# Optimization experiments

Hardware: AMD Instinct MI355X
Metric: run time of the kernel (lower is better)

The kernel has to match this reference:

```python
"""One inference step of a 1-layer hybrid decoder trunk with parallel head groups (Hymba-style).

Each layer: a single combined input projection whose columns are split between a Mamba-2 SSD
head group and a Gated DeltaNet head group; both read the same input. Each group has its own causal
depthwise conv, its own chunked causal scan and its own SiLU-gated RMSNorm. Outputs are concatenated
over head groups into ONE output projection, followed by the DeepNorm post-norm
x <- LayerNorm(ALPHA * x + out).

Inputs:
  x_prompt        (BATCH, SEQ, D_MODEL)        new sequences, positions 0..SEQ-1
  x_sample        (DEC_BATCH, DEC_SEQ, D_MODEL) new tokens at positions PAST_LEN..PAST_LEN+DEC_SEQ-1
  state_ssd       (DEPTH, DEC_BATCH, SSD_HEADS, SSD_HEAD_DIM, SSD_STATE)   SSD recurrent state
  state_ssd_conv  (DEPTH, DEC_BATCH, CONV_K-1, SSD_CONV_DIM)               last raw x/B/C rows
  state_gdn       (DEPTH, DEC_BATCH, GDN_HEADS, GDN_HEAD_DIM, GDN_HEAD_DIM) delta-rule state (k x v)
  state_gdn_conv  (DEPTH, DEC_BATCH, CONV_K-1, GDN_CONV_DIM)               last raw q/k/v rows
  weights (leading DEPTH axis).
Returns the tuple
  (y_prompt (BATCH,SEQ,D_MODEL), y_sample (DEC_BATCH,DEC_SEQ,D_MODEL),
   new_state_ssd_prompt (DEPTH,BATCH,SSD_HEADS,SSD_HEAD_DIM,SSD_STATE),
   new_state_ssd_conv_prompt (DEPTH,BATCH,CONV_K-1,SSD_CONV_DIM),
   new_state_gdn_prompt (DEPTH,BATCH,GDN_HEADS,GDN_HEAD_DIM,GDN_HEAD_DIM),
   new_state_gdn_conv_prompt (DEPTH,BATCH,CONV_K-1,GDN_CONV_DIM),
   new_state_ssd_sample, new_state_ssd_conv_sample, new_state_gdn_sample, new_state_gdn_conv_sample
   (same layouts with DEC_BATCH)).
"""
import math
import jax, jax.numpy as jnp
from jax import lax

D_MODEL = 4096
BATCH = 4
SEQ = 2048
DEPTH = 1
DEC_BATCH = 128
DEC_SEQ = 1

MIX_WIDTH = 2 * D_MODEL
SSD_WIDTH = MIX_WIDTH // 2
GDN_WIDTH = MIX_WIDTH - SSD_WIDTH
SSD_HEAD_DIM = 64
SSD_HEADS = SSD_WIDTH // SSD_HEAD_DIM
SSD_GROUPS = 8
SSD_HPG = SSD_HEADS // SSD_GROUPS
SSD_STATE = 128
SSD_CONV_DIM = SSD_WIDTH + 2 * SSD_GROUPS * SSD_STATE
GDN_HEAD_DIM = 128
GDN_HEADS = GDN_WIDTH // GDN_HEAD_DIM
GDN_QK_WIDTH = GDN_HEADS * GDN_HEAD_DIM
GDN_CONV_DIM = 2 * GDN_QK_WIDTH + GDN_WIDTH
CONV_K = 4
CHUNK = 64
D_IN_PROJ = SSD_WIDTH + SSD_CONV_DIM + SSD_HEADS + GDN_CONV_DIM + GDN_WIDTH + 2 * GDN_HEADS
ALPHA = (2 * DEPTH) ** 0.25
DEEPNORM_BETA = (8 * DEPTH) ** -0.25
NORM_EPS = 1e-6


def _split_points():
    sizes = [SSD_WIDTH, SSD_CONV_DIM, SSD_HEADS, GDN_CONV_DIM, GDN_WIDTH, GDN_HEADS, GDN_HEADS]
    pts, acc = [], 0
    for s in sizes[:-1]:
        acc += s
        pts.append(acc)
    return pts


def _causal_conv_silu(u, prev, w, b):
    L = u.shape[1]
    full = jnp.concatenate([prev.astype(u.dtype), u], axis=1)
    acc = full[:, 0:L] * w[0]
    for j in range(1, CONV_K):
        acc = acc + full[:, j:j + L] * w[j]
    if b is not None:
        acc = acc + b
    return jax.nn.silu(acc), full[:, L:]


def _to_chunks(a, q, nc):
    pad = nc * q - a.shape[1]
    a = jnp.pad(a, [(0, 0), (0, pad)] + [(0, 0)] * (a.ndim - 2))
    a = a.reshape((a.shape[0], nc, q) + a.shape[2:])
    return jnp.moveaxis(a, 1, 0)


def _from_chunks(ys, L):
    ys = jnp.moveaxis(ys, 0, 1)
    return ys.reshape((ys.shape[0], -1) + ys.shape[3:])[:, :L]


def _ssd_scan(xdt, dA, Bm, Cm, h0):
    L = xdt.shape[1]
    q = min(CHUNK, L)
    nc = -(-L // q)
    tri = jnp.tril(jnp.ones((q, q), bool))[None, :, :, None, None]

    def step(h, inp):
        xdt_c, dA_c, B_c, C_c = inp
        cum = jnp.cumsum(dA_c, axis=1)
        decay = jnp.exp(jnp.where(tri, cum[:, :, None] - cum[:, None, :], -jnp.inf))
        cb = jnp.einsum('btgn,bsgn->btsg', C_c, B_c)
        y = jnp.einsum('btsg,btsgh,bsghp->btghp', cb, decay, xdt_c)
        y = y + jnp.einsum('btgn,bghpn->btghp', C_c, h) * jnp.exp(cum)[..., None]
        last = cum[:, -1]
        w_s = jnp.exp(last[:, None] - cum)
        h = h * jnp.exp(last)[..., None, None] + jnp.einsum('bsgn,bsgh,bsghp->bghpn', B_c, w_s, xdt_c)
        return h, y

    hT, ys = lax.scan(step, h0, (_to_chunks(xdt, q, nc), _to_chunks(dA, q, nc),
                                 _to_chunks(Bm, q, nc), _to_chunks(Cm, q, nc)))
    return _from_chunks(ys, L), hT


def _gdn_scan(qh, kh, vh, g, beta, S0):
    L = qh.shape[1]
    q = min(CHUNK, L)
    nc = -(-L // q)
    tri = jnp.tril(jnp.ones((q, q), bool))
    tri_strict = jnp.tril(jnp.ones((q, q), bool), -1)
    eye = jnp.eye(q, dtype=jnp.float32)

    def step(S, inp):
        q_c, k_c, v_c, g_c, b_c = inp
        cum = jnp.cumsum(g_c, axis=1)
        cum_h = jnp.moveaxis(cum, 1, 2)
        b_h = jnp.moveaxis(b_c, 1, 2)
        decay = jnp.exp(jnp.where(tri, cum_h[..., :, None] - cum_h[..., None, :], -jnp.inf))
        kk = jnp.einsum('bthd,bshd->bhts', k_c, k_c)
        M = jnp.where(tri_strict, kk * decay * b_h[..., :, None], 0.0) + eye
        v_beta = jnp.einsum('bthd,bth->bhtd', v_c, b_c)
        k_beta = jnp.einsum('bthd,bth->bhtd', k_c, b_c * jnp.exp(cum))
        U = lax.linalg.triangular_solve(M, v_beta, left_side=True, lower=True)
        W = lax.linalg.triangular_solve(M, k_beta, left_side=True, lower=True)
        v_new = U - jnp.einsum('bhtk,bhkv->bhtv', W, S)
        qk = jnp.einsum('bthd,bshd->bhts', q_c, k_c) * decay
        o = (jnp.einsum('bthk,bhkv->bthv', q_c * jnp.exp(cum)[..., None], S)
             + jnp.einsum('bhts,bhsv->bthv', qk, v_new))
        last = cum_h[..., -1]
        S = (S * jnp.exp(last)[..., None, None]
             + jnp.einsum('bshk,bhs,bhsv->bhkv', k_c, jnp.exp(last[..., None] - cum_h), v_new))
        return S, o

    ST, os_ = lax.scan(step, S0, (_to_chunks(qh, q, nc), _to_chunks(kh, q, nc), _to_chunks(vh, q, nc),
                                  _to_chunks(g, q, nc), _to_chunks(beta, q, nc)))
    return _from_chunks(os_, L), ST


def _rms(x):
    return x * lax.rsqrt(jnp.mean(x * x, axis=-1, keepdims=True) + NORM_EPS)


def _l2norm(x):
    return x * lax.rsqrt(jnp.sum(x * x, axis=-1, keepdims=True) + NORM_EPS)


def _layernorm(x, g, b):
    xf = x.astype(jnp.float32)
    mu = jnp.mean(xf, axis=-1, keepdims=True)
    xc = xf - mu
    var = jnp.mean(xc * xc, axis=-1, keepdims=True)
    return (xc * lax.rsqrt(var + 1e-5) * g + b).astype(x.dtype)


def _layer(x, h_ssd, conv_ssd, s_gdn, conv_gdn, w_in, ssd_conv_w, ssd_conv_b, ssd_dt_bias, ssd_a_log,
           ssd_d, ssd_norm_w, gdn_conv_w, gdn_dt_bias, gdn_a_log, gdn_norm_w, w_out, ln_g, ln_b):
    f32 = jnp.float32
    Bsz, L, _ = x.shape
    proj = x @ w_in
    z_s, xbc, dt_raw, qkv, z_g, b_raw, a_raw = jnp.split(proj, _split_points(), axis=-1)

    xbc, conv_ssd_new = _causal_conv_silu(xbc, conv_ssd, ssd_conv_w, ssd_conv_b)
    xs, Bm, Cm = jnp.split(xbc.astype(f32), [SSD_WIDTH, SSD_WIDTH + SSD_GROUPS * SSD_STATE], axis=-1)
    xs = xs.reshape(Bsz, L, SSD_GROUPS, SSD_HPG, SSD_HEAD_DIM)
    Bm = Bm.reshape(Bsz, L, SSD_GROUPS, SSD_STATE)
    Cm = Cm.reshape(Bsz, L, SSD_GROUPS, SSD_STATE)
    dt = jax.nn.softplus(dt_raw.astype(f32) + ssd_dt_bias).reshape(Bsz, L, SSD_GROUPS, SSD_HPG)
    A = -jnp.exp(ssd_a_log.astype(f32)).reshape(SSD_GROUPS, SSD_HPG)
    h0 = h_ssd.astype(f32).reshape(Bsz, SSD_GROUPS, SSD_HPG, SSD_HEAD_DIM, SSD_STATE)
    y, h_new = _ssd_scan(xs * dt[..., None], dt * A, Bm, Cm, h0)
    y = y + xs * ssd_d.astype(f32).reshape(SSD_GROUPS, SSD_HPG)[..., None]
    u = y.reshape(Bsz, L, SSD_WIDTH) * jax.nn.silu(z_s.astype(f32))
    y_ssd = _rms(u.reshape(Bsz, L, SSD_GROUPS, -1)).reshape(Bsz, L, SSD_WIDTH) * ssd_norm_w

    qkv, conv_gdn_new = _causal_conv_silu(qkv, conv_gdn, gdn_conv_w, None)
    qg, kg, vg = jnp.split(qkv.astype(f32), [GDN_QK_WIDTH, 2 * GDN_QK_WIDTH], axis=-1)
    qg = _l2norm(qg.reshape(Bsz, L, GDN_HEADS, GDN_HEAD_DIM)) * (GDN_HEAD_DIM ** -0.5)
    kg = _l2norm(kg.reshape(Bsz, L, GDN_HEADS, GDN_HEAD_DIM))
    vg = vg.reshape(Bsz, L, GDN_HEADS, GDN_HEAD_DIM)
    beta = jax.nn.sigmoid(b_raw.astype(f32))
    g = -jnp.exp(gdn_a_log.astype(f32)) * jax.nn.softplus(a_raw.astype(f32) + gdn_dt_bias)
    o, s_new = _gdn_scan(qg, kg, vg, g, beta, s_gdn.astype(f32))
    zg = jax.nn.silu(z_g.astype(f32)).reshape(Bsz, L, GDN_HEADS, GDN_HEAD_DIM)
    y_gdn = (_rms(o) * gdn_norm_w * zg).reshape(Bsz, L, GDN_WIDTH)

    mix = jnp.concatenate([y_ssd, y_gdn], axis=-1).astype(x.dtype)
    out = mix @ w_out
    x_new = _layernorm(ALPHA * x + out, ln_g, ln_b)
    h_new = h_new.reshape(Bsz, SSD_HEADS, SSD_HEAD_DIM, SSD_STATE)
    return x_new, h_new, conv_ssd_new, s_new, conv_gdn_new


def setup_inputs(seed: int = 0) -> dict:
    key = jax.random.key(seed)
    ks = jax.random.split(key, 24)
    f32 = jnp.float32

    def nrm(k, shape, s):
        return s * jax.random.normal(k, shape, f32)

    def dt_bias(k, n):
        dt = jnp.exp(jax.random.uniform(k, (DEPTH, n), f32, math.log(1e-3), math.log(1e-1)))
        return dt + jnp.log(-jnp.expm1(-dt))

    def a_log(k, n):
        return jnp.log(jax.random.uniform(k, (DEPTH, n), f32, 1.0, 16.0))

    return {
        'x_prompt': nrm(ks[0], (BATCH, SEQ, D_MODEL), 1.0),
        'x_sample': nrm(ks[1], (DEC_BATCH, DEC_SEQ, D_MODEL), 1.0),
        'state_ssd': nrm(ks[2], (DEPTH, DEC_BATCH, SSD_HEADS, SSD_HEAD_DIM, SSD_STATE), 0.5),
        'state_ssd_conv': nrm(ks[3], (DEPTH, DEC_BATCH, CONV_K - 1, SSD_CONV_DIM), 1.0),
        'state_gdn': nrm(ks[4], (DEPTH, DEC_BATCH, GDN_HEADS, GDN_HEAD_DIM, GDN_HEAD_DIM), GDN_HEAD_DIM ** -0.5),
        'state_gdn_conv': nrm(ks[5], (DEPTH, DEC_BATCH, CONV_K - 1, GDN_CONV_DIM), 1.0),
        'w_in': nrm(ks[6], (DEPTH, D_MODEL, D_IN_PROJ), D_MODEL ** -0.5),
        'ssd_conv_w': nrm(ks[7], (DEPTH, CONV_K, SSD_CONV_DIM), CONV_K ** -0.5),
        'ssd_conv_b': nrm(ks[8], (DEPTH, SSD_CONV_DIM), 0.02),
        'ssd_dt_bias': dt_bias(ks[9], SSD_HEADS),
        'ssd_a_log': a_log(ks[10], SSD_HEADS),
        'ssd_d': 1.0 + nrm(ks[11], (DEPTH, SSD_HEADS), 0.1),
        'ssd_norm_w': 1.0 + nrm(ks[12], (DEPTH, SSD_WIDTH), 0.1),
        'gdn_conv_w': nrm(ks[13], (DEPTH, CONV_K, GDN_CONV_DIM), CONV_K ** -0.5),
        'gdn_dt_bias': dt_bias(ks[14], GDN_HEADS),
        'gdn_a_log': a_log(ks[15], GDN_HEADS),
        'gdn_norm_w': 1.0 + nrm(ks[16], (DEPTH, GDN_HEAD_DIM), 0.1),
        'w_out': nrm(ks[17], (DEPTH, MIX_WIDTH, D_MODEL), DEEPNORM_BETA * MIX_WIDTH ** -0.5),
        'ln_g': 1.0 + nrm(ks[18], (DEPTH, D_MODEL), 0.1),
        'ln_b': nrm(ks[19], (DEPTH, D_MODEL), 0.02),
    }


def reference(x_prompt, x_sample, state_ssd, state_ssd_conv, state_gdn, state_gdn_conv, w_in, ssd_conv_w,
              ssd_conv_b, ssd_dt_bias, ssd_a_log, ssd_d, ssd_norm_w, gdn_conv_w, gdn_dt_bias, gdn_a_log,
              gdn_norm_w, w_out, ln_g, ln_b):
    bp = x_prompt.shape[0]
    hp, hs = x_prompt, x_sample
    p_ssd, p_ssd_conv, p_gdn, p_gdn_conv = [], [], [], []
    s_ssd, s_ssd_conv, s_gdn, s_gdn_conv = [], [], [], []
    for l in range(DEPTH):
        wl = (w_in[l], ssd_conv_w[l], ssd_conv_b[l], ssd_dt_bias[l], ssd_a_log[l], ssd_d[l], ssd_norm_w[l],
              gdn_conv_w[l], gdn_dt_bias[l], gdn_a_log[l], gdn_norm_w[l], w_out[l], ln_g[l], ln_b[l])
        hp, a1, a2, a3, a4 = _layer(
            hp,
            jnp.zeros((bp, SSD_HEADS, SSD_HEAD_DIM, SSD_STATE), jnp.float32),
            jnp.zeros((bp, CONV_K - 1, SSD_CONV_DIM), x_prompt.dtype),
            jnp.zeros((bp, GDN_HEADS, GDN_HEAD_DIM, GDN_HEAD_DIM), jnp.float32),
            jnp.zeros((bp, CONV_K - 1, GDN_CONV_DIM), x_prompt.dtype),
            *wl)
        p_ssd.append(a1); p_ssd_conv.append(a2); p_gdn.append(a3); p_gdn_conv.append(a4)
        hs, b1, b2, b3, b4 = _layer(hs, state_ssd[l], state_ssd_conv[l], state_gdn[l], state_gdn_conv[l], *wl)
        s_ssd.append(b1); s_ssd_conv.append(b2); s_gdn.append(b3); s_gdn_conv.append(b4)
    return (hp, hs,
            jnp.stack(p_ssd), jnp.stack(p_ssd_conv), jnp.stack(p_gdn), jnp.stack(p_gdn_conv),
            jnp.stack(s_ssd), jnp.stack(s_ssd_conv), jnp.stack(s_gdn), jnp.stack(s_gdn_conv))
```

## Files before the change

kernel.hip:

```cpp
#include <hip/hip_runtime.h>
#include <cstdio>
#include <cstdint>

#ifndef PROBE_REP
#define PROBE_REP 0
#endif
#ifndef MK_FUSED
#define MK_FUSED 1
#endif

#define LAS __attribute__((address_space(3)))
typedef unsigned short bf16_t;
typedef short bf16x8 __attribute__((ext_vector_type(8)));
typedef float f32x4 __attribute__((ext_vector_type(4)));
typedef float f32x2v __attribute__((ext_vector_type(2)));
typedef unsigned u32x4 __attribute__((ext_vector_type(4)));
typedef unsigned u32x2 __attribute__((ext_vector_type(2)));

constexpr int DM = 4096, NTP = 8192, NTS = 128, NTOK = 8320, MPAD = 8448;
constexpr int NPROJ = 26752, P_LD = 26624, NPAD = 26880, MIXW = 8192, G_LD = 256;
constexpr int C_ZS = 0, C_XBC = 4096, C_QKV = 10240, C_ZG = 22528;
constexpr float ALPHA = 1.189207115002721f;
constexpr int LDS_BYTES = 163840;
constexpr int LDS_MISC = LDS_BYTES - 64;

constexpr size_t OFF_BAR = 0;
constexpr size_t OFF_XB  = 16384;
constexpr size_t OFF_WB  = OFF_XB  + (size_t)MPAD * DM * 2;
constexpr size_t OFF_WOB = OFF_WB  + (size_t)NPAD * DM * 2;
constexpr size_t OFF_P   = OFF_WOB + (size_t)DM * MIXW * 2;
constexpr size_t OFF_G32 = OFF_P   + (size_t)MPAD * P_LD * 2;
constexpr size_t OFF_MIX = OFF_G32 + (size_t)MPAD * G_LD * 4;
constexpr size_t OFF_U32 = OFF_MIX + (size_t)MPAD * MIXW * 2;
constexpr size_t OFF_R   = OFF_U32 + (size_t)MPAD * DM * 4;
constexpr size_t OFF_RPART = OFF_R + (size_t)MPAD * DM * 4;
constexpr size_t OFF_SF  = OFF_RPART + (size_t)16 * NTS * DM * 4;
constexpr size_t WS_END  = OFF_SF + (size_t)16 * 1024 * 1024;
constexpr int QCTR_WORD = 3584;

constexpr size_t O_YP = 0;
constexpr size_t O_YS = O_YP + (size_t)NTP * DM;
constexpr size_t O_SSD_P = O_YS + (size_t)NTS * DM;
constexpr size_t O_SSDC_P = O_SSD_P + (size_t)4 * 64 * 64 * 128;
constexpr size_t O_GDN_P = O_SSDC_P + (size_t)4 * 3 * 6144;
constexpr size_t O_GDNC_P = O_GDN_P + (size_t)4 * 32 * 128 * 128;
constexpr size_t O_SSD_S = O_GDNC_P + (size_t)4 * 3 * 12288;
constexpr size_t O_SSDC_S = O_SSD_S + (size_t)128 * 64 * 64 * 128;
constexpr size_t O_GDN_S = O_SSDC_S + (size_t)128 * 3 * 6144;
constexpr size_t O_GDNC_S = O_GDN_S + (size_t)128 * 32 * 128 * 128;

struct Params {
    const float* x_prompt; const float* x_sample; const float* state_ssd; const float* state_ssd_conv; const float* state_gdn; const float* state_gdn_conv;
    const float* w_in; const float* ssd_conv_w; const float* ssd_conv_b; const float* ssd_dt_bias; const float* ssd_a_log; const float* ssd_d; const float* ssd_norm_w;
    const float* gdn_conv_w; const float* gdn_dt_bias; const float* gdn_a_log; const float* gdn_norm_w; const float* w_out; const float* ln_g; const float* ln_b;
    float* out; unsigned char* ws;
};

__device__ __forceinline__ unsigned cvt_pk_bf16(float lo, float hi) { unsigned r; asm volatile("v_cvt_pk_bf16_f32 %0, %1, %2" : "=v"(r) : "v"(lo), "v"(hi)); return r; }
__device__ __forceinline__ float bf2f(bf16_t v) { return __uint_as_float(((unsigned)v) << 16); }
__device__ __forceinline__ bf16_t f2bf(float f) { unsigned u = __float_as_uint(f); u += 0x7FFFu + ((u >> 16) & 1u); return (bf16_t)(u >> 16); }
__device__ __forceinline__ float silu_f(float x) { return x / (1.f + __expf(-x)); }
__device__ __forceinline__ float sigmoid_f(float x) { return 1.f / (1.f + __expf(-x)); }
__device__ __forceinline__ float softplus_f(float x) { return x > 20.f ? x : log1pf(expf(x)); }
__device__ __forceinline__ f32x4 ldbf4(const bf16_t* p) { const u32x2 v = *(const u32x2*)p; f32x4 r; r[0] = __uint_as_float(v[0] << 16); r[1] = __uint_as_float(v[0] & 0xffff0000u); r[2] = __uint_as_float(v[1] << 16); r[3] = __uint_as_float(v[1] & 0xffff0000u); return r; }
__device__ __forceinline__ int opaque_tid() { int t = threadIdx.x; asm volatile("" : "+v"(t)); return t; }
__device__ __forceinline__ size_t tiled_off(int row, int col, int K) {
    const int r = row & 127, c = col & 63, st = (r >> 4) * 2 + (c >> 5), ob = (r & 15) * 64 + (c & 31) * 2;
    return ((size_t)(row >> 7) * (K >> 6) + (col >> 6)) * 8192 + ((st * 1024 + (ob ^ (((ob >> 9) & 1) << 5))) >> 1);
}
__device__ __forceinline__ float wave_sum(float v) {
#pragma unroll
    for (int m = 32; m >= 1; m >>= 1) v += __shfl_xor(v, m);
    return v;
}

#define XB_TMO      128
#define XB_XCNT(j)  (256  + 64 * (j))
#define XB_XSUB(j)  (1280 + 64 * (j))
#define XB_XGEN(j)  (2304 + 64 * (j))
#define XB_TOP      3328
#define XB_TOPGEN   3392
#define XCD_BAR_WORDS 3456
#define XB_SPIN_CAP (1u << 18)
__device__ __forceinline__ unsigned xb_ld(unsigned* p)              { return __hip_atomic_load(p, __ATOMIC_RELAXED, __HIP_MEMORY_SCOPE_AGENT); }
__device__ __forceinline__ unsigned xb_add(unsigned* p, unsigned v) { return __hip_atomic_fetch_add(p, v, __ATOMIC_RELAXED, __HIP_MEMORY_SCOPE_AGENT); }
__device__ __forceinline__ unsigned xb_xcc_id() { return (unsigned)__builtin_amdgcn_s_getreg((3 << 11) | 20) & 0xFu; }
#define XB_SPIN(cond, bar) do { unsigned _sp = 0; while (cond) { __builtin_amdgcn_s_sleep(1); \
    if ((++_sp & 255u) == 0u) { if (xb_ld(&(bar)[XB_TMO])) break; if (_sp > XB_SPIN_CAP) { atomicAdd(&(bar)[XB_TMO], 1u); break; } } } } while (0)
struct XcdBarrier { unsigned* bar; unsigned x; volatile LAS unsigned* st; };
__device__ __forceinline__ XcdBarrier xcd_barrier_post(unsigned* bar, volatile LAS unsigned* st) {
    XcdBarrier b; b.bar = bar; b.x = xb_xcc_id(); b.st = st;
    if (threadIdx.x == 0) (void)xb_add(&bar[XB_XCNT(b.x)], 1u);
    return b;
}
__device__ __forceinline__ void xcd_barrier_complete(unsigned* bar, unsigned x, unsigned& nloc, unsigned& nx) {
    const unsigned G = gridDim.x * gridDim.y * gridDim.z;
    unsigned sum, cnt, mine, sp = 0u;
    for (;;) {
        sum = 0u; cnt = 0u; mine = 0u;
#pragma unroll
        for (unsigned j = 0; j < 16; ++j) { const unsigned c = xb_ld(&bar[XB_XCNT(j)]); sum += c; cnt += (c > 0u) ? 1u : 0u; mine = (j == x) ? c : mine; }
        if (sum == G) break;
        __builtin_amdgcn_s_sleep(1);
        if ((++sp & 255u) == 0u) { if (xb_ld(&bar[XB_TMO])) break; if (sp > XB_SPIN_CAP) { atomicAdd(&bar[XB_TMO], 1u); break; } }
    }
    nloc = mine > 0u ? mine : 1u; nx = cnt > 0u ? cnt : 1u;
}
__device__ __forceinline__ void xcd_barrier(const XcdBarrier& b) {
    asm volatile("s_waitcnt vmcnt(0)" ::: "memory");
    __syncthreads();
    if (threadIdx.x == 0) {
        unsigned* bar = b.bar;
        __builtin_amdgcn_s_waitcnt(0);
        unsigned nloc = b.st[0], nx = b.st[1];
        if (nloc == 0u) { xcd_barrier_complete(bar, b.x, nloc, nx); b.st[0] = nloc; b.st[1] = nx; }
        const unsigned old = xb_add(&bar[XB_XSUB(b.x)], 1u);
        const unsigned gen = old / nloc;
        if (old + 1u == (gen + 1u) * nloc) {
            __builtin_amdgcn_fence(__ATOMIC_RELEASE, "agent");
            asm volatile("s_waitcnt vmcnt(0)" ::: "memory");
            const unsigned og = xb_add(&bar[XB_TOP], 1u);
            const unsigned tg = og / nx;
            if (og + 1u == (tg + 1u) * nx) xb_add(&bar[XB_TOPGEN], 1u);
            else XB_SPIN(xb_ld(&bar[XB_TOPGEN]) == tg, bar);
            __builtin_amdgcn_fence(__ATOMIC_ACQUIRE, "agent");
            xb_add(&bar[XB_XGEN(b.x)], 1u);
            asm volatile("s_waitcnt vmcnt(0)" ::: "memory");
        } else {
            XB_SPIN(xb_ld(&bar[XB_XGEN(b.x)]) == gen, bar);
            __builtin_amdgcn_fence(__ATOMIC_ACQUIRE, "agent");
            asm volatile("s_waitcnt vmcnt(0)" ::: "memory");
        }
    }
    __syncthreads();
}

namespace pg8 {
constexpr int BM = 256, BK = 64, HALF = 128, HTB = HALF * BK * 2, STAGE_BYTES = 8 * HTB, NXCD = 8, WGM = 8;
__host__ __device__ __forceinline__ int lds_byte(int r, int c) { const int st = (r >> 4) * 2 + (c >> 5), rr = r & 15, cc = c & 31, ob = rr * 64 + cc * 2; return st * 1024 + (ob ^ (((ob >> 9) & 1) << 5)); }
__host__ __device__ __forceinline__ void stage_rc(int b, int& R, int& C) { const int st = b / 1024, sb = b % 1024, swz = sb ^ (((sb >> 9) & 1) << 5); R = (st >> 1) * 16 + swz / 64; C = (st & 1) * 32 + (swz % 64) / 2; }
__host__ __device__ __forceinline__ int perm32(int rho) { const int n = rho >> 4, i = rho & 15; return 8 * (i >> 2) + 4 * n + (i & 3); }
struct Unit { int pm, pn; };
struct Gemm { const bf16_t* A; const bf16_t* Bt; int M, N, K; };
struct StaticOrder {
    int nM, nN, nwg, G, c; bool swapmn;
    __host__ __device__ void init(int M, int N, int G_, int c_, bool sw = false) { swapmn = sw; nM = (sw ? N : M) / BM; nN = (sw ? M : N) / BM; nwg = nM * nN; G = G_; c = c_; }
    __host__ __device__ bool next(int i, Unit& u) const {
        const long L = (long)i * G + c; if (L >= nwg) return false;
        int wgid = (int)L; { const int q = nwg / NXCD, r = nwg % NXCD, xcd = wgid % NXCD, off = wgid / NXCD; wgid = (xcd < r ? xcd * (q + 1) : r * (q + 1) + (xcd - r) * q) + off; }
        const int nig = WGM * nN, gid = wgid / nig, fm = gid * WGM, gsz = (nM - fm) < WGM ? (nM - fm) : WGM;
        const int a = fm + ((wgid % nig) % gsz), b = (wgid % nig) / gsz;
        u.pm = swapmn ? b : a; u.pn = swapmn ? a : b; return true;
    }
    __device__ __forceinline__ void a_ready(const Unit&) const {}
    __device__ __forceinline__ void done(const Unit&) const {}
};

struct EpiProj {
    static constexpr bool PERM = true, AFTER_DRAIN = false;
    bf16_t* P; float* G;
    __device__ __forceinline__ void operator()(const f32x4 (&acc)[2][2][4][2], const Unit& u, int wr, int wc, int fr, int fq) const {
        const int row0 = u.pm * BM + wr * 64 + fr;
        if (u.pn < 104) {
            const int col0 = u.pn * BM + wc * 32 + 8 * fq;
#pragma unroll
            for (int ai = 0; ai < 2; ++ai)
#pragma unroll
                for (int m = 0; m < 4; ++m) { bf16_t* rowp = P + (size_t)(row0 + ai * HALF + m * 16) * P_LD + col0;
#pragma unroll
                    for (int bj = 0; bj < 2; ++bj) { const f32x4 v0 = acc[ai][bj][m][0], v1 = acc[ai][bj][m][1];
                        u32x4 w; w[0] = cvt_pk_bf16(v0[0], v0[1]); w[1] = cvt_pk_bf16(v0[2], v0[3]); w[2] = cvt_pk_bf16(v1[0], v1[1]); w[3] = cvt_pk_bf16(v1[2], v1[3]);
                        *(u32x4*)(rowp + bj * HALF) = w; } }
        } else {
#pragma unroll
            for (int ai = 0; ai < 2; ++ai)
#pragma unroll
                for (int m = 0; m < 4; ++m) { float* rowp = G + (size_t)(row0 + ai * HALF + m * 16) * G_LD + wc * 32 + 8 * fq;
                    *(f32x4*)(rowp) = acc[ai][0][m][0]; *(f32x4*)(rowp + 4) = acc[ai][0][m][1]; }
        }
    }
};
struct EpiOut {
    static constexpr bool PERM = false, AFTER_DRAIN = false;
    float* R; const float* xp; const float* xs;
    __device__ __forceinline__ void operator()(const f32x4 (&acc)[2][2][4][2], const Unit& u, int wr, int wc, int fr, int fq) const {
        const int row0 = u.pm * BM + wr * 64 + fr, col0 = u.pn * BM + wc * 32 + 4 * fq;
#pragma unroll
        for (int ai = 0; ai < 2; ++ai)
#pragma unroll
            for (int m = 0; m < 4; ++m) { const int r = row0 + ai * HALF + m * 16;
                { const float* xr = xp + (size_t)r * DM; float* rr = R + (size_t)r * DM;
#pragma unroll
                    for (int bj = 0; bj < 2; ++bj)
#pragma unroll
                        for (int n = 0; n < 2; ++n) { const int c = col0 + bj * HALF + n * 16; const f32x4 xv = *(const f32x4*)(xr + c); *(f32x4*)(rr + c) = acc[ai][bj][m][n] + ALPHA * xv; } } }
    }
};

template <class Epi, class Sched, bool ALIGN_EPI = false, bool SP2 = false>
__device__ __forceinline__ void gemm_phase(LAS unsigned char* lds, const Gemm g, const Sched& S, const Epi& E) {
    const int tid = threadIdx.x, wid = __builtin_amdgcn_readfirstlane(tid >> 6), lane = tid & 63, wr = wid >> 2, wc = wid & 3, fr = lane & 15, fq = lane >> 4;
    const int K = g.K, nt = K / BK;
    unsigned voffA[2], voffB[2];
#pragma unroll
    for (int i = 0; i < 2; ++i) { voffA[i] = (unsigned)(tid * 16 + i * 8192); voffB[i] = voffA[i]; }
    const size_t kstep = (size_t)(HTB);
    const size_t hstep = (size_t)HALF * K * 2;
    const size_t tstep = 2 * hstep;
    const unsigned ldsw = (unsigned)wid * 1024u;
    const int aoff = lds_byte(wr * 64 + fr, fq * 8), boff = lds_byte(wc * 32 + fr, fq * 8);
#define PG8_SA(b, h) (((b) * 2 + (h)) * HTB)
#define PG8_SB(b, h) ((4 + (b) * 2 + (h)) * HTB)
#define PG8_STAGE(bufoff, gbase, voff) do { _Pragma("unroll") for (int _i = 0; _i < 2; ++_i) \
        __builtin_amdgcn_global_load_lds((const unsigned*)((const char*)(gbase) + (voff)[_i]), (LAS unsigned*)(lds + (bufoff) + ldsw + _i * 8192), 16, 0, 0); } while (0)
#define PG8_LDA(dst, b, h) do { _Pragma("unroll") for (int m = 0; m < 4; ++m) _Pragma("unroll") for (int k = 0; k < 2; ++k) dst[m][k] = *(const LAS bf16x8*)(lds + PG8_SA(b, h) + aoff + m * 2048 + k * 1024); } while (0)
#define PG8_LDB(dst, b, h) do { _Pragma("unroll") for (int n = 0; n < 2; ++n) _Pragma("unroll") for (int k = 0; k < 2; ++k) dst[n][k] = *(const LAS bf16x8*)(lds + PG8_SB(b, h) + boff + n * 2048 + k * 1024); } while (0)
#define PG8_MMA(ai, bj, At, Bt) do { __builtin_amdgcn_s_setprio(1); _Pragma("unroll") for (int m = 0; m < 4; ++m) _Pragma("unroll") for (int n = 0; n < 2; ++n) _Pragma("unroll") for (int k = 0; k < 2; ++k) \
        acc[ai][bj][m][n] = __builtin_amdgcn_mfma_f32_16x16x32_bf16(Bt[n][k], At[m][k], acc[ai][bj][m][n], 0, 0, 0); __builtin_amdgcn_s_setprio(0); } while (0)
#define PG8_WAIT_V(n) asm volatile("s_waitcnt vmcnt(" #n ")" ::: "memory")
#define PG8_WAIT_L(n) asm volatile("s_waitcnt lgkmcnt(" #n ")" ::: "memory")
#define PG8_BAR __builtin_amdgcn_s_barrier()
#define PG8_SCHED __builtin_amdgcn_sched_barrier(0)
    Unit cur, nxt; int ui = 0;
    if (!S.next(0, cur)) return;
    f32x4 acc[2][2][4][2];
#pragma unroll
    for (int a = 0; a < 2; ++a)
#pragma unroll
        for (int b = 0; b < 2; ++b)
#pragma unroll
            for (int m = 0; m < 4; ++m)
#pragma unroll
                for (int n = 0; n < 2; ++n) acc[a][b][m][n] = (f32x4){0.f, 0.f, 0.f, 0.f};
    bf16x8 At[4][2], B0[2][2], B1[2][2];
    const char* cA = (const char*)g.A + (size_t)cur.pm * tstep; const char* cB = (const char*)g.Bt + (size_t)cur.pn * tstep;
    S.a_ready(cur);
    if constexpr (SP2) {
        PG8_STAGE(PG8_SB(0, 0), cB, voffB); PG8_STAGE(PG8_SB(0, 1), cB + hstep, voffB); PG8_STAGE(PG8_SA(0, 0), cA, voffA); PG8_STAGE(PG8_SA(0, 1), cA + hstep, voffA);
        if (wr == 1) PG8_BAR;
        PG8_WAIT_V(2); PG8_BAR;
        PG8_STAGE(PG8_SB(1, 0), cB + kstep, voffB); PG8_STAGE(PG8_SA(1, 0), cA + kstep, voffA); PG8_STAGE(PG8_SB(1, 1), cB + hstep + kstep, voffB);
        PG8_WAIT_V(6); PG8_BAR;
    } else {
        PG8_STAGE(PG8_SB(0, 0), cB, voffB); PG8_STAGE(PG8_SA(0, 0), cA, voffA); PG8_STAGE(PG8_SB(0, 1), cB + hstep, voffB); PG8_STAGE(PG8_SA(0, 1), cA + hstep, voffA);
        if (wr == 1) PG8_BAR;
        PG8_WAIT_V(4); PG8_BAR;
        PG8_STAGE(PG8_SB(1, 0), cB + kstep, voffB); PG8_STAGE(PG8_SA(1, 0), cA + kstep, voffA); PG8_STAGE(PG8_SB(1, 1), cB + hstep + kstep, voffB);
        PG8_WAIT_V(6); PG8_BAR;
    }
    for (;;) {
        const bool has_next = S.next(ui + 1, nxt);
        const char* nA = has_next ? (const char*)g.A + (size_t)nxt.pm * tstep : cA; const char* nB = has_next ? (const char*)g.Bt + (size_t)nxt.pn * tstep : cB;
        for (int t = 0; t < nt; t += 2) {
            const bool last = (t == nt - 2);
            const char* a1 = cA + (size_t)(t + 1) * kstep;
            const char* a2 = last ? nA : cA + (size_t)(t + 2) * kstep; const char* b2 = last ? nB : cB + (size_t)(t + 2) * kstep;
            const char* a3 = a2 + kstep; const char* b3 = b2 + kstep;
            if (last && has_next) S.a_ready(nxt);
            if constexpr (SP2) {
            PG8_LDB(B0, 0, 0); PG8_LDB(B1, 0, 1); PG8_SCHED; PG8_LDA(At, 0, 0); PG8_STAGE(PG8_SA(1, 1), a1 + hstep, voffA);
            PG8_WAIT_V(8); PG8_WAIT_L(0); PG8_BAR; PG8_MMA(0, 0, At, B0); PG8_MMA(0, 1, At, B1); PG8_BAR; PG8_SCHED;
            PG8_LDA(At, 0, 1); PG8_STAGE(PG8_SB(0, 0), b2, voffB); PG8_STAGE(PG8_SB(0, 1), b2 + hstep, voffB); PG8_STAGE(PG8_SA(0, 0), a2, voffA);
            PG8_WAIT_V(8); PG8_WAIT_L(0); PG8_BAR; PG8_MMA(1, 0, At, B0); PG8_MMA(1, 1, At, B1); PG8_BAR; PG8_SCHED;
            PG8_LDB(B0, 1, 0); PG8_LDB(B1, 1, 1); PG8_SCHED; PG8_LDA(At, 1, 0); PG8_STAGE(PG8_SA(0, 1), a2 + hstep, voffA);
            PG8_WAIT_V(8); PG8_WAIT_L(0); PG8_BAR; PG8_MMA(0, 0, At, B0); PG8_MMA(0, 1, At, B1); PG8_BAR; PG8_SCHED;
            PG8_LDA(At, 1, 1); PG8_STAGE(PG8_SB(1, 0), b3, voffB); PG8_STAGE(PG8_SB(1, 1), b3 + hstep, voffB); PG8_STAGE(PG8_SA(1, 0), a3, voffA);
            PG8_WAIT_V(8); PG8_WAIT_L(0); PG8_BAR; PG8_MMA(1, 0, At, B0); PG8_MMA(1, 1, At, B1); PG8_BAR; PG8_SCHED;
            } else {
            PG8_LDB(B0, 0, 0); PG8_SCHED; PG8_LDA(At, 0, 0); PG8_STAGE(PG8_SA(1, 1), a1 + hstep, voffA);
            PG8_WAIT_L(8); PG8_BAR; PG8_WAIT_L(0); PG8_MMA(0, 0, At, B0); PG8_BAR; PG8_SCHED;
            PG8_LDB(B1, 0, 1); PG8_STAGE(PG8_SB(0, 0), b2, voffB);
            PG8_BAR; PG8_WAIT_L(0); PG8_MMA(0, 1, At, B1); PG8_BAR;
            PG8_LDA(At, 0, 1); PG8_STAGE(PG8_SA(0, 0), a2, voffA);
            PG8_BAR; PG8_WAIT_L(0); PG8_MMA(1, 0, At, B0); PG8_BAR; PG8_SCHED;
            PG8_STAGE(PG8_SB(0, 1), b2 + hstep, voffB);
            PG8_WAIT_V(6); PG8_BAR; PG8_MMA(1, 1, At, B1); PG8_BAR;
            PG8_LDB(B0, 1, 0); PG8_SCHED; PG8_LDA(At, 1, 0); PG8_STAGE(PG8_SA(0, 1), a2 + hstep, voffA);
            PG8_WAIT_L(8); PG8_BAR; PG8_WAIT_L(0); PG8_MMA(0, 0, At, B0); PG8_BAR; PG8_SCHED;
            PG8_LDB(B1, 1, 1); PG8_STAGE(PG8_SB(1, 0), b3, voffB);
            PG8_BAR; PG8_WAIT_L(0); PG8_MMA(0, 1, At, B1); PG8_BAR;
            PG8_LDA(At, 1, 1); PG8_STAGE(PG8_SA(1, 0), a3, voffA);
            PG8_BAR; PG8_WAIT_L(0); PG8_MMA(1, 0, At, B0); PG8_BAR; PG8_SCHED;
            PG8_STAGE(PG8_SB(1, 1), b3 + hstep, voffB);
            PG8_WAIT_V(6); PG8_BAR; PG8_MMA(1, 1, At, B1); PG8_BAR;
            }
        }
        if constexpr (ALIGN_EPI) { if (wr == 0) PG8_BAR; }
        if constexpr (!Epi::AFTER_DRAIN) { E(acc, cur, wr, wc, fr, fq); S.done(cur); }
        if (!has_next) break;
#pragma unroll
        for (int a = 0; a < 2; ++a)
#pragma unroll
            for (int b = 0; b < 2; ++b)
#pragma unroll
                for (int m = 0; m < 4; ++m)
#pragma unroll
                    for (int n = 0; n < 2; ++n) acc[a][b][m][n] = (f32x4){0.f, 0.f, 0.f, 0.f};
        cur = nxt; cA = nA; cB = nB; ++ui;
        if constexpr (ALIGN_EPI) { if (wr == 1) PG8_BAR; }
    }
    PG8_WAIT_V(0);
    if constexpr (!ALIGN_EPI) { if (wr == 0) PG8_BAR; }
    PG8_BAR;
#undef PG8_SA
#undef PG8_SB
#undef PG8_STAGE
#undef PG8_LDA
#undef PG8_LDB
#undef PG8_MMA
#undef PG8_WAIT_V
#undef PG8_WAIT_L
#undef PG8_BAR
#undef PG8_SCHED
}
}

template <bool REMAP, bool PERM>
__device__ __forceinline__ void tconv(const float* __restrict__ src, int ldsrc, bf16_t* __restrict__ dst, int K, int ntn, LAS unsigned char* lds) {
    LAS unsigned* T = (LAS unsigned*)lds;
    const int tid = threadIdx.x, nkt = K / 128, total = nkt * ntn;
    for (int tile = blockIdx.x; tile < total; tile += gridDim.x) {
        const int nt = tile / nkt, kt = tile - nt * nkt, n0 = nt * 64, k0 = kt * 128;
        int on0 = n0; bool zero = false;
        if (REMAP) { if (n0 < 10240) on0 = n0; else if (n0 < 26624) on0 = n0 + 64; else if (n0 < 26688) on0 = n0 - 26624 + 10240; else if (n0 < 26752) on0 = n0; else zero = true; }
#pragma unroll
        for (int i = 0; i < 2; ++i) {
            const int rp = (tid >> 4) + 32 * i, c4 = tid & 15;
            f32x4 v0 = (f32x4){0.f, 0.f, 0.f, 0.f}, v1 = v0;
            if (!zero) { const float* s = src + (size_t)(k0 + 2 * rp) * ldsrc + on0 + c4 * 4; v0 = *(const f32x4*)s; v1 = *(const f32x4*)(s + ldsrc); }
#pragma unroll
            for (int j = 0; j < 4; ++j) T[(c4 * 4 + j) * 65 + rp] = cvt_pk_bf16(v0[j], v1[j]);
        }
        __syncthreads();
#pragma unroll
        for (int i = 0; i < 2; ++i) {
            const int n = (tid >> 4) + 32 * i, kc = tid & 15;
            u32x4 v; v[0] = T[n * 65 + kc * 4]; v[1] = T[n * 65 + kc * 4 + 1]; v[2] = T[n * 65 + kc * 4 + 2]; v[3] = T[n * 65 + kc * 4 + 3];
            int nn = n0 + n;
            if (PERM) { const int x = nn & 31; nn = (nn & ~31) + 16 * ((x >> 2) & 1) + 4 * (x >> 3) + (x & 3); }
            *(u32x4*)(dst + tiled_off(nn, k0 + kc * 8, K)) = v;
        }
        __syncthreads();
    }
}
__device__ __forceinline__ void phase_convert(const Params& p, LAS unsigned char* lds) {
    bf16_t* Xb = (bf16_t*)(p.ws + OFF_XB);
    const size_t n8 = (size_t)MPAD * DM / 8;
    for (size_t i = (size_t)blockIdx.x * 512 + threadIdx.x; i < n8; i += (size_t)gridDim.x * 512) {
        const size_t e = i * 8; const int row = (int)(e / DM);
        f32x4 a = (f32x4){0.f, 0.f, 0.f, 0.f}, b = a;
        if (row < NTP) { a = *(const f32x4*)(p.x_prompt + e); b = *(const f32x4*)(p.x_prompt + e + 4); }
        else if (row < NTOK) { const size_t e2 = e - (size_t)NTP * DM; a = *(const f32x4*)(p.x_sample + e2); b = *(const f32x4*)(p.x_sample + e2 + 4); }
        u32x4 o; o[0] = cvt_pk_bf16(a[0], a[1]); o[1] = cvt_pk_bf16(a[2], a[3]); o[2] = cvt_pk_bf16(b[0], b[1]); o[3] = cvt_pk_bf16(b[2], b[3]);
        *(u32x4*)(Xb + tiled_off(row, (int)(e - (size_t)row * DM), DM)) = o;
    }
    { u32x4* mz = (u32x4*)((bf16_t*)(p.ws + OFF_MIX) + (size_t)NTOK * MIXW); const size_t nz = (size_t)(MPAD - NTOK) * MIXW / 8;
      for (size_t i = (size_t)blockIdx.x * 512 + threadIdx.x; i < nz; i += (size_t)gridDim.x * 512) mz[i] = (u32x4){0u, 0u, 0u, 0u}; }
    tconv<true, true>(p.w_in, NPROJ, (bf16_t*)(p.ws + OFF_WB), DM, NPAD / 64, lds);
    tconv<false, false>(p.w_out, DM, (bf16_t*)(p.ws + OFF_WOB), MIXW, DM / 64, lds);
}

constexpr int N_GDN_P = 128, N_SSD_P = 128, N_GDN_S = 2048, N_SSD_S = 1024, N_ITEMS = N_GDN_P + N_SSD_P + N_GDN_S + N_SSD_S;
constexpr int GO_LD = 132;
constexpr size_t SF_SXA = 0;
constexpr size_t SF_GQ  = SF_SXA + (size_t)NTS * 6144;
constexpr size_t SF_SDT = SF_GQ + (size_t)NTS * 12288;
constexpr size_t SF_SEA = SF_SDT + (size_t)NTS * 64;
constexpr size_t SF_GB  = SF_SEA + (size_t)NTS * 64;
constexpr size_t SF_GEG = SF_GB + (size_t)NTS * 32;
constexpr size_t SF_GO  = SF_GEG + (size_t)NTS * 32;
constexpr size_t SF_END = SF_GO + (size_t)NTS * 4096;

__device__ __forceinline__ void phase_sample_front(const Params& p) {
    const bf16_t* P = (const bf16_t*)(p.ws + OFF_P); const float* G = (const float*)(p.ws + OFF_G32); float* SF = (float*)(p.ws + OFF_SF);
    const int tid = threadIdx.x, lane = tid & 63;
    for (int item = blockIdx.x; item < NTS * 4; item += gridDim.x) {
        const int tok = item >> 2, sec = item & 3; const size_t row = (size_t)(NTP + tok);
        if (sec == 0) {
#pragma unroll 1
            for (int i = 0; i < 3; ++i) { const int ch = (tid + i * 512) * 4;
                f32x4 a = *(const f32x4*)(p.ssd_conv_b + ch);
#pragma unroll
                for (int j = 0; j < 4; ++j) { const f32x4 wv = *(const f32x4*)(p.ssd_conv_w + j * 6144 + ch);
                    const f32x4 rv = j < 3 ? *(const f32x4*)(p.state_ssd_conv + ((size_t)tok * 3 + j) * 6144 + ch) : ldbf4(P + row * P_LD + C_XBC + ch);
                    if (j >= 1) *(f32x4*)(p.out + O_SSDC_S + ((size_t)tok * 3 + (j - 1)) * 6144 + ch) = rv;
                    a += wv * rv; }
                *(f32x4*)(SF + SF_SXA + (size_t)tok * 6144 + ch) = (f32x4){silu_f(a[0]), silu_f(a[1]), silu_f(a[2]), silu_f(a[3])}; }
            if (tid < 64) { const float dt = softplus_f(G[row * G_LD + tid] + p.ssd_dt_bias[tid]); SF[SF_SDT + tok * 64 + tid] = dt; SF[SF_SEA + tok * 64 + tid] = expf(-expf(p.ssd_a_log[tid]) * dt); }
        } else {
            const int gs = sec - 1;
#pragma unroll 1
            for (int i = 0; i < 2; ++i) { const int cl = (tid + i * 512) * 4, ch = gs * 4096 + cl;
                f32x4 a = (f32x4){0.f, 0.f, 0.f, 0.f};
#pragma unroll
                for (int j = 0; j < 4; ++j) { const f32x4 wv = *(const f32x4*)(p.gdn_conv_w + j * 12288 + ch);
                    const f32x4 rv = j < 3 ? *(const f32x4*)(p.state_gdn_conv + ((size_t)tok * 3 + j) * 12288 + ch) : ldbf4(P + row * P_LD + C_QKV + ch);
                    if (j >= 1) *(f32x4*)(p.out + O_GDNC_S + ((size_t)tok * 3 + (j - 1)) * 12288 + ch) = rv;
                    a += wv * rv; }
                f32x4 o = (f32x4){silu_f(a[0]), silu_f(a[1]), silu_f(a[2]), silu_f(a[3])};
                if (gs < 2) {
                    float ss = o[0] * o[0] + o[1] * o[1] + o[2] * o[2] + o[3] * o[3];
                    ss += __shfl_xor(ss, 1); ss += __shfl_xor(ss, 2); ss += __shfl_xor(ss, 4); ss += __shfl_xor(ss, 8); ss += __shfl_xor(ss, 16);
                    const float rn = rsqrtf(ss + 1e-6f) * (gs == 0 ? 0.08838834764831845f : 1.f); o = o * rn; }
                *(f32x4*)(SF + SF_GQ + (size_t)tok * 12288 + ch) = o; }
            if (gs == 0 && tid < 32) { const float araw = G[row * G_LD + 96 + tid], braw = G[row * G_LD + 64 + tid];
                SF[SF_GB + tok * 32 + tid] = sigmoid_f(braw); SF[SF_GEG + tok * 32 + tid] = expf(-expf(p.gdn_a_log[tid]) * softplus_f(araw + p.gdn_dt_bias[tid])); }
        }
    }
    (void)lane;
}

__device__ __forceinline__ void ssd_sample_item(const Params& p, const int tok, const int g) {
    const float* SF = (const float*)(p.ws + OFF_SF); const bf16_t* P = (const bf16_t*)(p.ws + OFF_P);
    const int tid = opaque_tid(), w = tid >> 6, lane = tid & 63, half = lane >> 5, nq = lane & 31, h = g * 8 + w;
    const f32x4 B4 = *(const f32x4*)(SF + SF_SXA + (size_t)tok * 6144 + 4096 + g * 128 + nq * 4), C4 = *(const f32x4*)(SF + SF_SXA + (size_t)tok * 6144 + 5120 + g * 128 + nq * 4);
    const float xs_mine = SF[SF_SXA + (size_t)tok * 6144 + h * 64 + lane], dt = SF[SF_SDT + tok * 64 + h], eA = SF[SF_SEA + tok * 64 + h];
    const float z = bf2f(P[(size_t)(NTP + tok) * P_LD + C_ZS + h * 64 + lane]);
    const float xdt_mine = xs_mine * dt;
    const float* Hin = p.state_ssd + ((size_t)(tok * 64 + h) * 64 + 32 * half) * 128 + nq * 4; float* Hout = p.out + O_SSD_S + ((size_t)(tok * 64 + h) * 64 + 32 * half) * 128 + nq * 4;
    float y_mine = 0.f;
    f32x4 buf[2][8];
#pragma unroll
    for (int i = 0; i < 8; ++i) buf[0][i] = *(const f32x4*)(Hin + (size_t)i * 128);
#pragma unroll
    for (int bb = 0; bb < 4; ++bb) {
        if (bb < 3) {
#pragma unroll
            for (int i = 0; i < 8; ++i) buf[(bb + 1) & 1][i] = *(const f32x4*)(Hin + (size_t)((bb + 1) * 8 + i) * 128); }
#pragma unroll
        for (int i = 0; i < 8; ++i) { const int it = bb * 8 + i;
            const float xdt = __shfl(xdt_mine, it + 32 * half);
            const f32x4 hn = eA * buf[bb & 1][i] + xdt * B4;
            *(f32x4*)(Hout + (size_t)it * 128) = hn;
            float y = hn[0] * C4[0] + hn[1] * C4[1] + hn[2] * C4[2] + hn[3] * C4[3];
            y += __shfl_xor(y, 1); y += __shfl_xor(y, 2); y += __shfl_xor(y, 4); y += __shfl_xor(y, 8); y += __shfl_xor(y, 16);
            y_mine = (nq == it) ? y : y_mine; }
    }
    ((float*)(p.ws + OFF_U32))[(size_t)(NTP + tok) * DM + h * 64 + lane] = (y_mine + xs_mine * p.ssd_d[h]) * silu_f(z);
}
__device__ __forceinline__ void gdn_sample_item(const Params& p, const int tok, const int hp) {
    const float* SF = (const float*)(p.ws + OFF_SF); float* SFo = (float*)(p.ws + OFF_SF);
    const int tid = opaque_tid(), w = tid >> 6, lane = tid & 63, dg = lane >> 3, e4 = lane & 7, h = hp * 2 + (w >> 2), es = w & 3;
    const float* Sin = p.state_gdn + ((size_t)(tok * 32 + h) * 128 + dg * 16) * 128 + es * 32 + e4 * 4; float* Sout = p.out + O_GDN_S + ((size_t)(tok * 32 + h) * 128 + dg * 16) * 128 + es * 32 + e4 * 4;
    f32x4 S[16];
#pragma unroll
    for (int i = 0; i < 16; ++i) S[i] = *(const f32x4*)(Sin + (size_t)i * 128);
    const float* qp = SF + SF_GQ + (size_t)tok * 12288 + h * 128 + dg * 16; const float* kp = qp + 4096;
    f32x4 q4[4], k4[4];
#pragma unroll
    for (int i = 0; i < 4; ++i) { q4[i] = *(const f32x4*)(qp + 4 * i); k4[i] = *(const f32x4*)(kp + 4 * i); }
    const f32x4 v4 = *(const f32x4*)(SF + SF_GQ + (size_t)tok * 12288 + 8192 + h * 128 + es * 32 + e4 * 4);
    const float beta = SF[SF_GB + tok * 32 + h], eg = SF[SF_GEG + tok * 32 + h];
    f32x4 ks = (f32x4){0.f, 0.f, 0.f, 0.f};
#pragma unroll
    for (int i = 0; i < 16; ++i) ks += k4[i >> 2][i & 3] * S[i];
#pragma unroll
    for (int c = 0; c < 4; ++c) { ks[c] += __shfl_xor(ks[c], 8); ks[c] += __shfl_xor(ks[c], 16); ks[c] += __shfl_xor(ks[c], 32); }
    const f32x4 vn = beta * (v4 - eg * ks);
    f32x4 o = (f32x4){0.f, 0.f, 0.f, 0.f};
#pragma unroll
    for (int i = 0; i < 16; ++i) { S[i] = eg * S[i] + k4[i >> 2][i & 3] * vn; *(f32x4*)(Sout + (size_t)i * 128) = S[i]; o += q4[i >> 2][i & 3] * S[i]; }
#pragma unroll
    for (int c = 0; c < 4; ++c) { o[c] += __shfl_xor(o[c], 8); o[c] += __shfl_xor(o[c], 16); o[c] += __shfl_xor(o[c], 32); }
    if (dg == 0) *(f32x4*)(SFo + SF_GO + (size_t)tok * 4096 + h * 128 + es * 32 + e4 * 4) = o;
}

typedef __bf16 bf16x2_t __attribute__((ext_vector_type(2)));
typedef short bf16x4 __attribute__((ext_vector_type(4)));
__device__ __forceinline__ unsigned pk_bf16(float lo, float hi) { const f32x2v v = {lo, hi}; return __builtin_bit_cast(unsigned, __builtin_convertvector(v, bf16x2_t)); }
__device__ __forceinline__ bf16x8 pack2(const f32x4 lo, const f32x4 hi) { u32x4 r; r[0] = pk_bf16(lo[0], lo[1]); r[1] = pk_bf16(lo[2], lo[3]); r[2] = pk_bf16(hi[0], hi[1]); r[3] = pk_bf16(hi[2], hi[3]); return __builtin_bit_cast(bf16x8, r); }
__device__ __forceinline__ bf16x8 ld_perm(const LAS bf16_t* rowp, int q) { const u32x2 a = *(const LAS u32x2*)(rowp + 4 * q), b = *(const LAS u32x2*)(rowp + 16 + 4 * q); u32x4 r; r[0] = a[0]; r[1] = a[1]; r[2] = b[0]; r[3] = b[1]; return __builtin_bit_cast(bf16x8, r); }
__device__ __forceinline__ bf16x8 ld_nat(const LAS bf16_t* rowp, int q) { return *(const LAS bf16x8*)(rowp + 8 * q); }
#define MFMA16(a, b, c) __builtin_amdgcn_mfma_f32_16x16x32_bf16((a), (b), (c), 0, 0, 0)

#define BAR_LDS() do { asm volatile("s_waitcnt lgkmcnt(0)" ::: "memory"); __builtin_amdgcn_s_barrier(); asm volatile("" ::: "memory"); } while (0)
#define WAIT_VM0() asm volatile("s_waitcnt vmcnt(0)" ::: "memory")
#define LDP(base, off) __builtin_bit_cast(bf16x8, (u32x4){(*(const LAS u32x2*)((base) + (off)))[0], (*(const LAS u32x2*)((base) + (off)))[1], (*(const LAS u32x2*)((base) + (off) + 16))[0], (*(const LAS u32x2*)((base) + (off) + 16))[1]})
__device__ __forceinline__ float blo(unsigned v) { return __uint_as_float(v << 16); }
__device__ __forceinline__ float bhi(unsigned v) { return __uint_as_float(v & 0xffff0000u); }
__device__ __forceinline__ void dma_raw(LAS unsigned char* lds_raw, const bf16_t* P, const bf16_t* zsrc, const size_t rowbase, const int t0, const int c0, const int c1, const int c2, const int w, const int lane) {
#pragma unroll
    for (int kk = 0; kk < 7; ++kk) {
        int k = w + 8 * kk; k = k > 50 ? 50 : k;
        int seg = 4 * k + (lane >> 4); seg = seg > 200 ? 200 : seg;
        const int row = seg / 3, sec = seg - row * 3, tt = t0 - 3 + row;
        const bf16_t* src = tt >= 0 ? P + (rowbase + tt) * P_LD + (sec == 0 ? c0 : (sec == 1 ? c1 : c2)) : zsrc;
        __builtin_amdgcn_global_load_lds((const unsigned*)(src + (lane & 15) * 8), (LAS unsigned*)(lds_raw + k * 1024), 16, 0, 0);
    }
}
__device__ __forceinline__ float reduce16(float (&v)[16], const int lane) {
#pragma unroll
    for (int i = 0; i < 8; ++i) { const bool up = (lane & 32) != 0; const float send = up ? v[i] : v[i + 8], keep = up ? v[i + 8] : v[i]; v[i] = keep + __shfl_xor(send, 32); }
#pragma unroll
    for (int i = 0; i < 4; ++i) { const bool up = (lane & 16) != 0; const float send = up ? v[i] : v[i + 4], keep = up ? v[i + 4] : v[i]; v[i] = keep + __shfl_xor(send, 16); }
#pragma unroll
    for (int i = 0; i < 2; ++i) { const bool up = (lane & 8) != 0; const float send = up ? v[i] : v[i + 2], keep = up ? v[i + 2] : v[i]; v[i] = keep + __shfl_xor(send, 8); }
    { const bool up = (lane & 4) != 0; const float send = up ? v[0] : v[1], keep = up ? v[1] : v[0]; v[0] = keep + __shfl_xor(send, 4); }
    v[0] += __shfl_xor(v[0], 2); v[0] += __shfl_xor(v[0], 1);
    return v[0];
}

constexpr int GL_RAW = 0, GL_QA = 52224, GL_KA = 69632, GL_OB = GL_KA  , GL_KAT = 87040, GL_WL = 105472, GL_AB = 122880, GL_QK = 132096,
              GL_ADT = 141312, GL_TF = 145408, GL_TOK = 147456, GL_SSQ = 148480, GL_LAST = 148992, GL_WTS = 149056, GL_TOK2 = 155200;
__device__ __forceinline__ void gdn_chunk_item(const Params& p, LAS unsigned char* lds, const int b, const int h) {
    const bf16_t* P = (const bf16_t*)(p.ws + OFF_P); const float* G = (const float*)(p.ws + OFF_G32); bf16_t* MIX = (bf16_t*)(p.ws + OFF_MIX);
    const bf16_t* zsrc = (const bf16_t*)(p.ws + OFF_XB) + (size_t)NTOK * DM;
    const size_t rowbase = (size_t)b * 2048;
    const float Aneg = -expf(p.gdn_a_log[h]), dtb = p.gdn_dt_bias[h];
    const int c0 = C_QKV + h * 128, c1 = C_QKV + 4096 + h * 128, c2 = C_QKV + 8192 + h * 128;
    f32x4 Sacc[8];
#pragma unroll
    for (int j = 0; j < 8; ++j) Sacc[j] = (f32x4){0.f, 0.f, 0.f, 0.f};
    float g_araw = 0.f, g_braw = 0.f;
    {
        const int tid = opaque_tid(), lane = tid & 63, w = __builtin_amdgcn_readfirstlane(tid >> 6);
        for (int i = tid; i < (9216 * 2) / 4; i += 512) ((LAS unsigned*)(lds + GL_AB))[i] = 0u;
        for (int i = tid; i < 1536; i += 512) { const int j = i / 384, cc = i - j * 384; ((LAS float*)(lds + GL_WTS))[i] = p.gdn_conv_w[j * 12288 + (cc >> 7) * 4096 + h * 128 + (cc & 127)]; }
        dma_raw(lds + GL_RAW, P, zsrc, rowbase, 0, c0, c1, c2, w, lane);
        if (w == 0) { g_araw = G[(rowbase + lane) * G_LD + 96 + h]; g_braw = G[(rowbase + lane) * G_LD + 64 + h]; }
    }
#pragma unroll 1
    for (int c = 0; c < 32; ++c) {
        const int t0 = c * 64;
        if (c == 0) WAIT_VM0(); else asm volatile("s_waitcnt vmcnt(2)" ::: "memory");
        BAR_LDS();
        {
            const int tid = opaque_tid(), lane = tid & 63, w = tid >> 6;
            const LAS unsigned char* rawl = lds + GL_RAW + (8 * w) * 768 + lane * 4; const LAS float* wts = (const LAS float*)(lds + GL_WTS) + 2 * lane;
            float ssv[16];
#pragma unroll
            for (int sec = 0; sec < 2; ++sec) {
                f32x2v wj[4];
#pragma unroll
                for (int j = 0; j < 4; ++j) wj[j] = *(const LAS f32x2v*)(wts + j * 384 + sec * 128);
                float x0[11], x1[11];
#pragma unroll
                for (int rr = 0; rr < 11; ++rr) { const unsigned u = *(const LAS unsigned*)(rawl + rr * 768 + sec * 256); x0[rr] = blo(u); x1[rr] = bhi(u); }
                unsigned pk[8];
#pragma unroll
                for (int t = 0; t < 8; ++t) {
                    const float a0 = silu_f(wj[0][0] * x0[t] + wj[1][0] * x0[t + 1] + wj[2][0] * x0[t + 2] + wj[3][0] * x0[t + 3]);
                    const float a1 = silu_f(wj[0][1] * x1[t] + wj[1][1] * x1[t + 1] + wj[2][1] * x1[t + 2] + wj[3][1] * x1[t + 3]);
                    ssv[2 * t + sec] = a0 * a0 + a1 * a1; pk[t] = pk_bf16(a0, a1);
                    *(LAS unsigned*)(lds + (sec == 0 ? GL_QA : GL_KA) + ((8 * w + t) * 136 + 2 * lane) * 2) = pk[t];
                }
                if (sec == 1) {
                    u32x4 ke, ko;
#pragma unroll
                    for (int t2 = 0; t2 < 4; ++t2) { ke[t2] = (pk[2 * t2] & 0xffffu) | (pk[2 * t2 + 1] << 16); ko[t2] = (pk[2 * t2] >> 16) | (pk[2 * t2 + 1] & 0xffff0000u); }
                    *(LAS u32x4*)(lds + GL_KAT + ((2 * lane) * 72 + 8 * w) * 2) = ke; *(LAS u32x4*)(lds + GL_KAT + ((2 * lane + 1) * 72 + 8 * w) * 2) = ko;
                }
            }
            const float tot = reduce16(ssv, lane);
            if ((lane & 3) == 0) ((LAS float*)(lds + GL_SSQ))[16 * w + (lane >> 2)] = tot;
            if (c == 31 && w == 7) {
                float* convout = p.out + O_GDNC_P + (size_t)b * 3 * 12288 + h * 128 + 2 * lane;
#pragma unroll
                for (int j = 0; j < 3; ++j)
#pragma unroll
                    for (int sec = 0; sec < 3; ++sec) { const unsigned u = *(const LAS unsigned*)(lds + GL_RAW + ((64 + j) * 3 + sec) * 256 + lane * 4); *(f32x2v*)(convout + j * 12288 + sec * 4096) = (f32x2v){blo(u), bhi(u)}; }
            }
        }
        BAR_LDS();
        {
            const int tid = opaque_tid(), lane = tid & 63;
            if ((tid >> 6) == 0) {
                const LAS float* ssq = (const LAS float*)(lds + GL_SSQ);
                float cs = Aneg * softplus_f(g_araw + dtb); const float beta = sigmoid_f(g_braw);
                if (c < 31) { const size_t row = rowbase + t0 + 64 + lane; g_araw = G[row * G_LD + 96 + h]; g_braw = G[row * G_LD + 64 + h]; }
#pragma unroll
                for (int d = 1; d < 64; d <<= 1) { const float n = __shfl_up(cs, d); if (lane >= d) cs += n; }
                f32x4 tv; tv[0] = rsqrtf(ssq[lane * 2] + 1e-6f) * 0.08838834764831845f; tv[1] = rsqrtf(ssq[lane * 2 + 1] + 1e-6f); tv[2] = beta; tv[3] = cs;
                ((LAS f32x4*)(lds + GL_TOK))[lane] = tv; if (lane == 63) *(LAS float*)(lds + GL_LAST) = cs;
                const float lastv = __shfl(cs, 63), ec = __expf(cs);
                ((LAS f32x4*)(lds + GL_TOK2))[lane] = (f32x4){tv[0] * ec, tv[1] * __expf(lastv - cs), beta, tv[1] * beta * ec};
            }
        }
        BAR_LDS();
        {
            const int tid = opaque_tid(), w = tid >> 6, lane = tid & 63, r = lane & 15, q = lane >> 4;
#pragma unroll 1
            for (int job = w; job < 20; job += 8) {
                const int tj = job < 10 ? job : job - 10; const bool isQK = job >= 10;
                const int ti = tj >= 6 ? 3 : (tj >= 3 ? 2 : (tj >= 1 ? 1 : 0)), si = tj - (ti * (ti + 1)) / 2;
                const LAS bf16_t* Ab = (const LAS bf16_t*)(lds + (isQK ? GL_QA : GL_KA)) + (ti * 16 + r) * 136 + 8 * q; const LAS bf16_t* Bb = (const LAS bf16_t*)(lds + GL_KA) + (si * 16 + r) * 136 + 8 * q;
                f32x4 acc = (f32x4){0.f, 0.f, 0.f, 0.f};
#pragma unroll
                for (int kk = 0; kk < 4; ++kk) acc = MFMA16(*(const LAS bf16x8*)(Ab + kk * 32), *(const LAS bf16x8*)(Bb + kk * 32), acc);
                const int s = si * 16 + r; const f32x4 ts = ((const LAS f32x4*)(lds + GL_TOK))[s];
                const LAS f32x4* tq = (const LAS f32x4*)(lds + GL_TOK) + ti * 16 + 4 * q;
                float val[4];
#pragma unroll
                for (int reg = 0; reg < 4; ++reg) { const int t = ti * 16 + 4 * q + reg; const f32x4 tt = tq[reg]; const float dec = __expf(tt[3] - ts[3]);
                    val[reg] = isQK ? (s <= t ? acc[reg] * tt[0] * ts[1] * dec : 0.f) : (s < t ? -(acc[reg] * tt[1] * ts[1] * tt[2] * dec) : 0.f); }
                LAS bf16_t* dst = (LAS bf16_t*)(lds + (isQK ? GL_QK : GL_AB)) + (ti * 16 + 4 * q) * 72 + s;
                const bool diagKK = (!isQK) && (ti == si);
#pragma unroll
                for (int reg = 0; reg < 4; ++reg) dst[reg * 72] = diagKK ? (bf16_t)0 : (bf16_t)(pk_bf16(val[reg], 0.f) & 0xffffu);
                if (diagKK) *(LAS f32x4*)((LAS float*)(lds + GL_ADT) + (ti * 16 + r) * 16 + 4 * q) = (f32x4){val[0], val[1], val[2], val[3]};
            }
        }
        BAR_LDS();
        {
            const int tid = opaque_tid(), w = tid >> 6, lane = tid & 63, r = lane & 15, q = lane >> 4;
            if (w < 4) {
                const LAS float* A = (const LAS float*)(lds + GL_ADT) + w * 256;
                float tr[16];
#pragma unroll
                for (int j = 15; j >= 0; --j) { float v = (j == r) ? 1.f : 0.f;
#pragma unroll
                    for (int k = j + 1; k < 16; ++k) v += tr[k] * A[j * 16 + k];
                    tr[j] = v; }
                const float s0 = q == 0 ? tr[0] : (q == 1 ? tr[4] : (q == 2 ? tr[8] : tr[12])), s1 = q == 0 ? tr[1] : (q == 1 ? tr[5] : (q == 2 ? tr[9] : tr[13]));
                const float s2 = q == 0 ? tr[2] : (q == 1 ? tr[6] : (q == 2 ? tr[10] : tr[14])), s3 = q == 0 ? tr[3] : (q == 1 ? tr[7] : (q == 2 ? tr[11] : tr[15]));
                u32x2 tv; tv[0] = pk_bf16(s0, s1); tv[1] = pk_bf16(s2, s3); ((LAS u32x2*)(lds + GL_TF))[w * 64 + lane] = tv;
            }
        }
        BAR_LDS();
        f32x4 U[4];
        {
            const int tid = opaque_tid(), w = tid >> 6, lane = tid & 63, r = lane & 15, q = lane >> 4, E = w * 16 + r;
            const LAS f32x4* tq = (const LAS f32x4*)(lds + GL_TOK2) + 4 * q;
            const LAS bf16_t* RvE = (const LAS bf16_t*)(lds + GL_RAW) + ((4 * q) * 3 + 2) * 128 + E; const LAS bf16_t* KaE = (const LAS bf16_t*)(lds + GL_KA) + (4 * q) * 136 + E;
            const LAS bf16_t* AbR = (const LAS bf16_t*)(lds + GL_AB) + r * 72 + 4 * q;
            const LAS u32x2* TfL = (const LAS u32x2*)(lds + GL_TF) + lane;
            LAS bf16_t* WlE = (LAS bf16_t*)(lds + GL_WL) + (4 * q) * 136 + E;
            const LAS float* wv = (const LAS float*)(lds + GL_WTS) + 256 + E;
            const float w0 = wv[0], w1 = wv[384], w2 = wv[768], w3 = wv[1152];
            u32x4 XU[2], XW[2];
            XU[0] = XU[1] = XW[0] = XW[1] = (u32x4){0u, 0u, 0u, 0u};
#pragma unroll
            for (int i = 0; i < 4; ++i) {
                f32x4 au, aw; float xr[7];
#pragma unroll
                for (int k = 0; k < 7; ++k) xr[k] = bf2f(RvE[(16 * i + k) * 384]);
#pragma unroll
                for (int reg = 0; reg < 4; ++reg) { const f32x4 tt = tq[16 * i + reg];
                    au[reg] = silu_f(w0 * xr[reg] + w1 * xr[reg + 1] + w2 * xr[reg + 2] + w3 * xr[reg + 3]) * tt[2]; aw[reg] = bf2f(KaE[(16 * i + reg) * 136]) * tt[3]; }
                if (i >= 1) { const bf16x8 a = LDP(AbR, 16 * i * 72); au = MFMA16(a, __builtin_bit_cast(bf16x8, XU[0]), au); aw = MFMA16(a, __builtin_bit_cast(bf16x8, XW[0]), aw); }
                if (i == 3) { const bf16x8 a = LDP(AbR, 48 * 72 + 32); au = MFMA16(a, __builtin_bit_cast(bf16x8, XU[1]), au); aw = MFMA16(a, __builtin_bit_cast(bf16x8, XW[1]), aw); }
                const u32x2 tf = TfL[i * 64]; const u32x4 ta = (u32x4){tf[0], tf[1], 0u, 0u};
                const u32x4 yu = (u32x4){pk_bf16(au[0], au[1]), pk_bf16(au[2], au[3]), 0u, 0u}, yw = (u32x4){pk_bf16(aw[0], aw[1]), pk_bf16(aw[2], aw[3]), 0u, 0u};
                const f32x4 z4 = (f32x4){0.f, 0.f, 0.f, 0.f};
                const f32x4 xu = MFMA16(__builtin_bit_cast(bf16x8, ta), __builtin_bit_cast(bf16x8, yu), z4), xw = MFMA16(__builtin_bit_cast(bf16x8, ta), __builtin_bit_cast(bf16x8, yw), z4);
                U[i] = xu;
                XU[i >> 1][2 * (i & 1)] = pk_bf16(xu[0], xu[1]); XU[i >> 1][2 * (i & 1) + 1] = pk_bf16(xu[2], xu[3]);
                XW[i >> 1][2 * (i & 1)] = pk_bf16(xw[0], xw[1]); XW[i >> 1][2 * (i & 1) + 1] = pk_bf16(xw[2], xw[3]);
#pragma unroll
                for (int reg = 0; reg < 4; ++reg) WlE[(16 * i + reg) * 136] = (bf16_t)(pk_bf16(-xw[reg], 0.f) & 0xffffu);
            }
        }
        BAR_LDS();
        u32x4 zreg[2];
        {
            const int tid = opaque_tid(), lane = tid & 63, w = __builtin_amdgcn_readfirstlane(tid >> 6);
#pragma unroll
            for (int it = 0; it < 2; ++it) { const int idx = tid + it * 512; zreg[it] = *(const u32x4*)(P + (rowbase + t0 + (idx >> 4)) * P_LD + C_ZG + h * 128 + (idx & 15) * 8); }
            if (c < 31) dma_raw(lds + GL_RAW, P, zsrc, rowbase, t0 + 64, c0, c1, c2, w, lane);
        }
        {
            const int tid = opaque_tid(), w = tid >> 6, lane = tid & 63, r = lane & 15, q = lane >> 4, E = w * 16 + r;
            const LAS f32x4* tq = (const LAS f32x4*)(lds + GL_TOK2) + 4 * q;
            const LAS bf16_t* WlR = (const LAS bf16_t*)(lds + GL_WL) + r * 136 + 4 * q; const LAS bf16_t* QaR = (const LAS bf16_t*)(lds + GL_QA) + r * 136 + 4 * q;
            const LAS bf16_t* QkR = (const LAS bf16_t*)(lds + GL_QK) + r * 72 + 4 * q; const LAS bf16_t* KtR = (const LAS bf16_t*)(lds + GL_KAT) + r * 72 + 4 * q;
            LAS bf16_t* obE = (LAS bf16_t*)(lds + GL_OB) + (4 * q) * 136 + E;
            bf16x8 Sb[4];
#pragma unroll
            for (int kp = 0; kp < 4; ++kp) Sb[kp] = pack2(Sacc[2 * kp], Sacc[2 * kp + 1]);
            const float last = *(const LAS float*)(lds + GL_LAST);
            f32x4 vn[4], oo[4], vs[4];
#pragma unroll
            for (int i = 0; i < 4; ++i) { f32x4 acc = U[i];
#pragma unroll
                for (int kp = 0; kp < 4; ++kp) acc = MFMA16(LDP(WlR, 16 * i * 136 + 32 * kp), Sb[kp], acc);
                vn[i] = acc; }
#pragma unroll
            for (int i = 0; i < 4; ++i) { f32x4 acc = (f32x4){0.f, 0.f, 0.f, 0.f};
#pragma unroll
                for (int kp = 0; kp < 4; ++kp) acc = MFMA16(LDP(QaR, 16 * i * 136 + 32 * kp), Sb[kp], acc);
#pragma unroll
                for (int reg = 0; reg < 4; ++reg) { const f32x4 tt = tq[16 * i + reg]; acc[reg] *= tt[0]; vs[i][reg] = vn[i][reg] * tt[1]; }
                oo[i] = acc; }
            bf16x8 Vn[2], Vs[2];
            Vn[0] = pack2(vn[0], vn[1]); Vn[1] = pack2(vn[2], vn[3]); Vs[0] = pack2(vs[0], vs[1]); Vs[1] = pack2(vs[2], vs[3]);
#pragma unroll
            for (int i = 0; i < 4; ++i) {
                oo[i] = MFMA16(LDP(QkR, 16 * i * 72), Vn[0], oo[i]);
                if (i >= 2) oo[i] = MFMA16(LDP(QkR, 16 * i * 72 + 32), Vn[1], oo[i]);
            }
            const float el = __expf(last);
#pragma unroll
            for (int j = 0; j < 8; ++j) { f32x4 acc = Sacc[j] * el;
                acc = MFMA16(LDP(KtR, 16 * j * 72), Vs[0], acc); acc = MFMA16(LDP(KtR, 16 * j * 72 + 32), Vs[1], acc);
                Sacc[j] = acc; }
#pragma unroll
            for (int i = 0; i < 4; ++i)
#pragma unroll
                for (int reg = 0; reg < 4; ++reg) obE[(16 * i + reg) * 136] = (bf16_t)(pk_bf16(oo[i][reg], 0.f) & 0xffffu);
        }
        BAR_LDS();
        {
            const int tid = opaque_tid();
#pragma unroll
            for (int it = 0; it < 2; ++it) { const int idx = tid + it * 512, t = idx >> 4, e8 = (idx & 15) * 8;
                const u32x4 ov = *(const LAS u32x4*)(lds + GL_OB + (t * 136 + e8) * 2);
                float o[8];
#pragma unroll
                for (int k = 0; k < 4; ++k) { o[2 * k] = blo(ov[k]); o[2 * k + 1] = bhi(ov[k]); }
                float ss = 0.f;
#pragma unroll
                for (int k = 0; k < 8; ++k) ss += o[k] * o[k];
                ss += __shfl_xor(ss, 1); ss += __shfl_xor(ss, 2); ss += __shfl_xor(ss, 4); ss += __shfl_xor(ss, 8);
                const float rs = rsqrtf(ss * (1.f / 128.f) + 1e-6f);
                const f32x4 n0 = *(const f32x4*)(p.gdn_norm_w + e8), n1 = *(const f32x4*)(p.gdn_norm_w + e8 + 4);
                u32x4 res;
#pragma unroll
                for (int k = 0; k < 4; ++k) { const float za = blo(zreg[it][k]), zb = bhi(zreg[it][k]); const float na = k < 2 ? n0[2 * k] : n1[2 * k - 4], nb = k < 2 ? n0[2 * k + 1] : n1[2 * k - 3];
                    res[k] = pk_bf16(o[2 * k] * rs * na * silu_f(za), o[2 * k + 1] * rs * nb * silu_f(zb)); }
                *(u32x4*)(MIX + tiled_off((int)(rowbase + t0 + t), 4096 + h * 128 + e8, MIXW)) = res; }
        }
    }
    {
        const int tid = opaque_tid(), w = tid >> 6, lane = tid & 63, r = lane & 15, q = lane >> 4, E = w * 16 + r;
        float* So = p.out + O_GDN_P + (size_t)(b * 32 + h) * 16384 + (4 * q) * 128 + E;
#pragma unroll
        for (int j = 0; j < 8; ++j)
#pragma unroll
            for (int reg = 0; reg < 4; ++reg) So[(16 * j + reg) * 128] = Sacc[j][reg];
    }
}

constexpr int SL_RAW = 0, SL_CA = 52224, SL_BA = 69632, SL_BAT = 87040, SL_XST = 105472, SL_CB = 123904, SL_TOK = 133120, SL_LAST = 135168, SL_YB = 135232, SL_WTS = 152640, SL_BIAS = 158784;
__device__ __forceinline__ void ssd_chunk_item(const Params& p, LAS unsigned char* lds, const int b, const int g, const int hp) {
    const bf16_t* P = (const bf16_t*)(p.ws + OFF_P); const float* G = (const float*)(p.ws + OFF_G32); float* Uo = (float*)(p.ws + OFF_U32);
    const bf16_t* zsrc = (const bf16_t*)(p.ws + OFF_XB) + (size_t)NTOK * DM;
    const int h0 = g * 8 + hp * 2;
    const size_t rowbase = (size_t)b * 2048;
    const int c0 = C_XBC + h0 * 64, c1 = C_XBC + 4096 + g * 128, c2 = C_XBC + 5120 + g * 128;
    f32x4 Hacc[8];
#pragma unroll
    for (int j = 0; j < 8; ++j) Hacc[j] = (f32x4){0.f, 0.f, 0.f, 0.f};
    float g_dtraw = 0.f, g_A = 0.f, g_dtb = 0.f;
    {
        const int tid = opaque_tid(), lane = tid & 63, w = __builtin_amdgcn_readfirstlane(tid >> 6);
        for (int i = tid; i < 1536 + 384; i += 512) {
            const int j = i / 384, cc = i - j * 384, sec = cc >> 7, col = cc & 127, ch = sec == 0 ? h0 * 64 + col : (sec == 1 ? 4096 + g * 128 + col : 5120 + g * 128 + col);
            if (j < 4) ((LAS float*)(lds + SL_WTS))[i] = p.ssd_conv_w[j * 6144 + ch]; else ((LAS float*)(lds + SL_BIAS))[cc] = p.ssd_conv_b[ch]; }
        dma_raw(lds + SL_RAW, P, zsrc, rowbase, 0, c0, c1, c2, w, lane);
        if (w < 2) { const int hh = h0 + w; g_dtraw = G[(rowbase + lane) * G_LD + hh]; g_A = -expf(p.ssd_a_log[hh]); g_dtb = p.ssd_dt_bias[hh]; }
    }
#pragma unroll 1
    for (int c = 0; c < 32; ++c) {
        const int t0 = c * 64;
        if (c == 0) WAIT_VM0(); else asm volatile("s_waitcnt vmcnt(6)" ::: "memory");
        BAR_LDS();
        {
            const int tid = opaque_tid(), lane = tid & 63, w = tid >> 6;
            const LAS unsigned char* rawl = lds + SL_RAW + (8 * w) * 768 + lane * 4; const LAS float* wts = (const LAS float*)(lds + SL_WTS) + 2 * lane; const LAS float* bia = (const LAS float*)(lds + SL_BIAS) + 2 * lane;
#pragma unroll
            for (int sec = 0; sec < 3; ++sec) {
                f32x2v wj[4];
#pragma unroll
                for (int j = 0; j < 4; ++j) wj[j] = *(const LAS f32x2v*)(wts + j * 384 + sec * 128);
                const f32x2v bj = *(const LAS f32x2v*)(bia + sec * 128);
                float x0[11], x1[11];
#pragma unroll
                for (int rr = 0; rr < 11; ++rr) { const unsigned u = *(const LAS unsigned*)(rawl + rr * 768 + sec * 256); x0[rr] = blo(u); x1[rr] = bhi(u); }
                unsigned pk[8];
#pragma unroll
                for (int t = 0; t < 8; ++t) {
                    const float a0 = silu_f(bj[0] + wj[0][0] * x0[t] + wj[1][0] * x0[t + 1] + wj[2][0] * x0[t + 2] + wj[3][0] * x0[t + 3]);
                    const float a1 = silu_f(bj[1] + wj[0][1] * x1[t] + wj[1][1] * x1[t + 1] + wj[2][1] * x1[t + 2] + wj[3][1] * x1[t + 3]);
                    pk[t] = pk_bf16(a0, a1);
                    if (sec >= 1) *(LAS unsigned*)(lds + (sec == 1 ? SL_BA : SL_CA) + ((8 * w + t) * 136 + 2 * lane) * 2) = pk[t];
                }
                if (sec <= 1) {
                    u32x4 ke, ko;
#pragma unroll
                    for (int t2 = 0; t2 < 4; ++t2) { ke[t2] = (pk[2 * t2] & 0xffffu) | (pk[2 * t2 + 1] << 16); ko[t2] = (pk[2 * t2] >> 16) | (pk[2 * t2 + 1] & 0xffff0000u); }
                    *(LAS u32x4*)(lds + (sec == 0 ? SL_XST : SL_BAT) + ((2 * lane) * 72 + 8 * w) * 2) = ke; *(LAS u32x4*)(lds + (sec == 0 ? SL_XST : SL_BAT) + ((2 * lane + 1) * 72 + 8 * w) * 2) = ko;
                }
            }
            if (c == 31 && w == 7) {
                float* convout = p.out + O_SSDC_P + (size_t)b * 3 * 6144 + 2 * lane;
#pragma unroll
                for (int j = 0; j < 3; ++j)
#pragma unroll
                    for (int sec = 0; sec < 3; ++sec) { if (sec == 0 || hp == 0) { const unsigned u = *(const LAS unsigned*)(lds + SL_RAW + ((64 + j) * 3 + sec) * 256 + lane * 4);
                        *(f32x2v*)(convout + j * 6144 + (sec == 0 ? h0 * 64 : (sec == 1 ? 4096 + g * 128 : 5120 + g * 128))) = (f32x2v){blo(u), bhi(u)}; } }
            }
        }
        BAR_LDS();
        {
            const int tid = opaque_tid(), lane = tid & 63, r = lane & 15, q = lane >> 4, w = __builtin_amdgcn_readfirstlane(tid >> 6);
            if (c < 31) dma_raw(lds + SL_RAW, P, zsrc, rowbase, t0 + 64, c0, c1, c2, w, lane);
            if (w < 2) {
                const float dt = softplus_f(g_dtraw + g_dtb);
                if (c < 31) g_dtraw = G[(rowbase + t0 + 64 + lane) * G_LD + h0 + w];
                float cs = g_A * dt;
#pragma unroll
                for (int d = 1; d < 64; d <<= 1) { const float n = __shfl_up(cs, d); if (lane >= d) cs += n; }
                const float lastv = __shfl(cs, 63);
                ((LAS f32x4*)(lds + SL_TOK))[w * 64 + lane] = (f32x4){dt, cs, __expf(cs), dt * __expf(lastv - cs)}; if (lane == 63) ((LAS float*)(lds + SL_LAST))[w] = cs;
            } else {
#pragma unroll 1
                for (int job = w - 2; job < 10; job += 6) {
                    const int ti = job >= 6 ? 3 : (job >= 3 ? 2 : (job >= 1 ? 1 : 0)), si = job - (ti * (ti + 1)) / 2;
                    const LAS bf16_t* Ab = (const LAS bf16_t*)(lds + SL_CA) + (ti * 16 + r) * 136 + 8 * q; const LAS bf16_t* Bb = (const LAS bf16_t*)(lds + SL_BA) + (si * 16 + r) * 136 + 8 * q;
                    f32x4 acc = (f32x4){0.f, 0.f, 0.f, 0.f};
#pragma unroll
                    for (int kk = 0; kk < 4; ++kk) acc = MFMA16(*(const LAS bf16x8*)(Ab + kk * 32), *(const LAS bf16x8*)(Bb + kk * 32), acc);
                    LAS bf16_t* dst = (LAS bf16_t*)(lds + SL_CB) + (ti * 16 + 4 * q) * 72 + si * 16 + r;
#pragma unroll
                    for (int reg = 0; reg < 4; ++reg) dst[reg * 72] = (bf16_t)(pk_bf16(acc[reg], 0.f) & 0xffffu);
                }
            }
        }
        BAR_LDS();
        u32x4 zreg[2];
        {
            const int tid = opaque_tid();
#pragma unroll
            for (int it = 0; it < 2; ++it) { const int idx = tid + it * 512; zreg[it] = *(const u32x4*)(P + (rowbase + t0 + (idx >> 4)) * P_LD + C_ZS + h0 * 64 + (idx & 15) * 8); }
        }
        {
            const int tid = opaque_tid(), w = tid >> 6, lane = tid & 63, r = lane & 15, q = lane >> 4, hl = w >> 2, Pc = (w & 3) * 16 + r;
            const float Dh = p.ssd_d[h0 + hl];
            const LAS f32x4* tk = (const LAS f32x4*)(lds + SL_TOK) + hl * 64; const float last = ((const LAS float*)(lds + SL_LAST))[hl];
            const LAS bf16_t* XsP = (const LAS bf16_t*)(lds + SL_XST) + (hl * 64 + Pc) * 72;
            const LAS bf16_t* CaR = (const LAS bf16_t*)(lds + SL_CA) + r * 136 + 4 * q; const LAS bf16_t* CbR = (const LAS bf16_t*)(lds + SL_CB) + r * 72 + 8 * q;
            const LAS bf16_t* BtR = (const LAS bf16_t*)(lds + SL_BAT) + r * 72 + 8 * q;
            LAS bf16_t* ybE = (LAS bf16_t*)(lds + SL_YB) + (4 * q) * 136 + hl * 64 + Pc;
            bf16x8 Hb[4];
#pragma unroll
            for (int kp = 0; kp < 4; ++kp) Hb[kp] = pack2(Hacc[2 * kp], Hacc[2 * kp + 1]);
            bf16x8 xf[2], xw[2];
#pragma unroll
            for (int kp = 0; kp < 2; ++kp) { const u32x4 xv = *(const LAS u32x4*)(XsP + 32 * kp + 8 * q); xf[kp] = __builtin_bit_cast(bf16x8, xv);
                u32x4 xs;
#pragma unroll
                for (int e2 = 0; e2 < 4; ++e2) { const float wa = tk[32 * kp + 8 * q + 2 * e2][3], wb = tk[32 * kp + 8 * q + 2 * e2 + 1][3];
                    xs[e2] = pk_bf16(blo(xv[e2]) * wa, bhi(xv[e2]) * wb); }
                xw[kp] = __builtin_bit_cast(bf16x8, xs); }
#pragma unroll
            for (int i = 0; i < 4; ++i) {
                f32x4 acc = (f32x4){0.f, 0.f, 0.f, 0.f};
#pragma unroll
                for (int kp = 0; kp < 4; ++kp) acc = MFMA16(LDP(CaR, 16 * i * 136 + 32 * kp), Hb[kp], acc);
#pragma unroll
                for (int reg = 0; reg < 4; ++reg) acc[reg] *= tk[16 * i + 4 * q + reg][2];
                const int t = 16 * i + r; const float cum_t = tk[t][1];
#pragma unroll
                for (int kp = 0; kp < 2; ++kp) { if (kp <= (i >> 1)) {
                    const u32x4 cbv = *(const LAS u32x4*)(CbR + 16 * i * 72 + 32 * kp);
                    float lv[8];
#pragma unroll
                    for (int jj = 0; jj < 8; ++jj) { const int s = 32 * kp + 8 * q + jj; const f32x4 ts = tk[s]; const float cb = (jj & 1) ? bhi(cbv[jj >> 1]) : blo(cbv[jj >> 1]);
                        lv[jj] = s <= t ? cb * __expf(cum_t - ts[1]) * ts[0] : 0.f; }
                    const u32x4 lw = (u32x4){pk_bf16(lv[0], lv[1]), pk_bf16(lv[2], lv[3]), pk_bf16(lv[4], lv[5]), pk_bf16(lv[6], lv[7])};
                    acc = MFMA16(__builtin_bit_cast(bf16x8, lw), xf[kp], acc); } }
                const u32x2 xd = *(const LAS u32x2*)(XsP + 16 * i + 4 * q);
                acc[0] += blo(xd[0]) * Dh; acc[1] += bhi(xd[0]) * Dh; acc[2] += blo(xd[1]) * Dh; acc[3] += bhi(xd[1]) * Dh;
#pragma unroll
                for (int reg = 0; reg < 4; ++reg) ybE[(16 * i + reg) * 136] = (bf16_t)(pk_bf16(acc[reg], 0.f) & 0xffffu);
            }
            const float el = __expf(last);
#pragma unroll
            for (int j = 0; j < 8; ++j) { f32x4 acc = Hacc[j] * el;
                acc = MFMA16(*(const LAS bf16x8*)(BtR + 16 * j * 72), xw[0], acc); acc = MFMA16(*(const LAS bf16x8*)(BtR + 16 * j * 72 + 32), xw[1], acc);
                Hacc[j] = acc; }
        }
        BAR_LDS();
        {
            const int tid = opaque_tid();
#pragma unroll
            for (int it = 0; it < 2; ++it) { const int idx = tid + it * 512, t = idx >> 4, e8 = (idx & 15) * 8;
                const u32x4 yv = *(const LAS u32x4*)(lds + SL_YB + (t * 136 + e8) * 2);
                f32x4 o0, o1;
                o0[0] = blo(yv[0]) * silu_f(blo(zreg[it][0])); o0[1] = bhi(yv[0]) * silu_f(bhi(zreg[it][0])); o0[2] = blo(yv[1]) * silu_f(blo(zreg[it][1])); o0[3] = bhi(yv[1]) * silu_f(bhi(zreg[it][1]));
                o1[0] = blo(yv[2]) * silu_f(blo(zreg[it][2])); o1[1] = bhi(yv[2]) * silu_f(bhi(zreg[it][2])); o1[2] = blo(yv[3]) * silu_f(blo(zreg[it][3])); o1[3] = bhi(yv[3]) * silu_f(bhi(zreg[it][3]));
                float* up = Uo + (rowbase + t0 + t) * DM + h0 * 64 + e8; *(f32x4*)up = o0; *(f32x4*)(up + 4) = o1; }
        }
    }
    {
        const int tid = opaque_tid(), w = tid >> 6, lane = tid & 63, r = lane & 15, q = lane >> 4, hl = w >> 2, Pc = (w & 3) * 16 + r;
        float* Ho = p.out + O_SSD_P + ((size_t)(b * 64 + h0 + hl) * 64 + Pc) * 128 + 4 * q;
#pragma unroll
        for (int j = 0; j < 8; ++j) *(f32x4*)(Ho + 16 * j) = Hacc[j];
    }
}

__device__ __forceinline__ void phase_scan(const Params& p, LAS unsigned char* lds, const int qword = QCTR_WORD, const int item0 = 0, const int item_end = N_ITEMS) {
    LAS int* qslot = (LAS int*)(lds + LDS_MISC + 16);
    unsigned* qctr = (unsigned*)(p.ws + OFF_BAR) + qword;
    for (;;) {
        __syncthreads();
        if (threadIdx.x == 0) *qslot = item0 + (int)__hip_atomic_fetch_add(qctr, 1u, __ATOMIC_RELAXED, __HIP_MEMORY_SCOPE_AGENT);
        __syncthreads();
        const int item = __builtin_amdgcn_readfirstlane(*qslot);
        if (item >= item_end) break;
        if (item < N_GDN_P) gdn_chunk_item(p, lds, item >> 5, item & 31);
        else if (item < N_GDN_P + N_SSD_P) { const int i = item - N_GDN_P; ssd_chunk_item(p, lds, i >> 5, (i >> 2) & 7, i & 3); }
        else if (item < N_GDN_P + N_SSD_P + N_GDN_S) { const int i = item - N_GDN_P - N_SSD_P; gdn_sample_item(p, i >> 4, i & 15); }
        else { const int i = item - N_GDN_P - N_SSD_P - N_GDN_S; ssd_sample_item(p, i >> 3, i & 7); }
    }
}

__device__ __forceinline__ void phase_outproj_sample(const Params& p, LAS unsigned char* lds) {
    const int tid = threadIdx.x, wid = __builtin_amdgcn_readfirstlane(tid >> 6), lane = tid & 63, wr = wid >> 2, wc = wid & 3, fr = lane & 15, fq = lane >> 4;
    const int aoff = pg8::lds_byte(wr * 64 + fr, fq * 8), boff = pg8::lds_byte((wc & 1) * 64 + fr, fq * 8) + 16384 + (wc >> 1) * 16384;
    for (int u = blockIdx.x; u < 256; u += gridDim.x) {
        const int pn = u & 15, ks = u >> 4;
        const char* gA = (const char*)(p.ws + OFF_MIX) + ((size_t)64 * 128 + ks * 8) * 16384;
        const char* gB0 = (const char*)(p.ws + OFF_WOB) + ((size_t)(2 * pn) * 128 + ks * 8) * 16384; const char* gB1 = gB0 + (size_t)128 * 16384;
#define OS_ISSUE(kt, st) do { _Pragma("unroll") for (int pc = 0; pc < 6; ++pc) { const char* s_ = (pc < 2 ? gA : (pc < 4 ? gB0 : gB1)) + (size_t)(kt) * 16384 + (pc & 1) * 8192 + tid * 16; \
            __builtin_amdgcn_global_load_lds((const unsigned*)s_, (LAS unsigned*)(lds + (st) * 49152 + pc * 8192 + wid * 1024), 16, 0, 0); } } while (0)
        f32x4 acc[4][4];
#pragma unroll
        for (int m = 0; m < 4; ++m)
#pragma unroll
            for (int n = 0; n < 4; ++n) acc[m][n] = (f32x4){0.f, 0.f, 0.f, 0.f};
        OS_ISSUE(0, 0); OS_ISSUE(1, 1); OS_ISSUE(2, 2);
#pragma unroll
        for (int kt = 0; kt < 8; ++kt) {
            if (kt <= 5) asm volatile("s_waitcnt vmcnt(12)" ::: "memory"); else if (kt == 6) asm volatile("s_waitcnt vmcnt(6)" ::: "memory"); else asm volatile("s_waitcnt vmcnt(0)" ::: "memory");
            __builtin_amdgcn_s_barrier(); asm volatile("" ::: "memory");
            const LAS unsigned char* sb = lds + (kt % 3) * 49152;
            bf16x8 af[4][2], bfr[4][2];
#pragma unroll
            for (int m = 0; m < 4; ++m)
#pragma unroll
                for (int k = 0; k < 2; ++k) { af[m][k] = *(const LAS bf16x8*)(sb + aoff + m * 2048 + k * 1024); bfr[m][k] = *(const LAS bf16x8*)(sb + boff + m * 2048 + k * 1024); }
#pragma unroll
            for (int m = 0; m < 4; ++m)
#pragma unroll
                for (int n = 0; n < 4; ++n)
#pragma unroll
                    for (int k = 0; k < 2; ++k) acc[m][n] = __builtin_amdgcn_mfma_f32_16x16x32_bf16(bfr[n][k], af[m][k], acc[m][n], 0, 0, 0);
            asm volatile("s_waitcnt lgkmcnt(0)" ::: "memory"); __builtin_amdgcn_s_barrier(); asm volatile("" ::: "memory");
            if (kt + 3 < 8) OS_ISSUE(kt + 3, kt % 3);
        }
#undef OS_ISSUE
        float* Rp = (float*)(p.ws + OFF_RPART) + ((size_t)ks * NTS + wr * 64 + fr) * DM + pn * 256 + wc * 64 + 4 * fq;
#pragma unroll
        for (int m = 0; m < 4; ++m)
#pragma unroll
            for (int n = 0; n < 4; ++n) *(f32x4*)(Rp + (size_t)(m * 16) * DM + n * 16) = acc[m][n];
    }
    __syncthreads();
}

__device__ __forceinline__ void phase_ssdnorm(const Params& p) {
    const float* U = (const float*)(p.ws + OFF_U32); bf16_t* MIX = (bf16_t*)(p.ws + OFF_MIX);
    const int lane = threadIdx.x & 63, gw = blockIdx.x * 8 + (threadIdx.x >> 6), nw = gridDim.x * 8;
    for (int it = gw; it < NTOK * 8; it += nw) {
        const int row = it >> 3, g = it & 7; const size_t off = (size_t)row * DM + g * 512 + lane * 8;
        const f32x4 a = *(const f32x4*)(U + off), b = *(const f32x4*)(U + off + 4);
        const float ss = wave_sum(a[0] * a[0] + a[1] * a[1] + a[2] * a[2] + a[3] * a[3] + b[0] * b[0] + b[1] * b[1] + b[2] * b[2] + b[3] * b[3]);
        const float rs = rsqrtf(ss * (1.f / 512.f) + 1e-6f);
        const f32x4 wa = *(const f32x4*)(p.ssd_norm_w + g * 512 + lane * 8), wb = *(const f32x4*)(p.ssd_norm_w + g * 512 + lane * 8 + 4);
        u32x4 o; o[0] = cvt_pk_bf16(a[0] * rs * wa[0], a[1] * rs * wa[1]); o[1] = cvt_pk_bf16(a[2] * rs * wa[2], a[3] * rs * wa[3]);
        o[2] = cvt_pk_bf16(b[0] * rs * wb[0], b[1] * rs * wb[1]); o[3] = cvt_pk_bf16(b[2] * rs * wb[2], b[3] * rs * wb[3]);
        *(u32x4*)(MIX + tiled_off(row, g * 512 + lane * 8, MIXW)) = o;
    }
    const float* GO = (const float*)(p.ws + OFF_SF) + SF_GO; const bf16_t* P = (const bf16_t*)(p.ws + OFF_P);
    for (int it = gw; it < NTS * 32; it += nw) {
        const int tok = it >> 5, h = it & 31;
        const float o0 = GO[(size_t)tok * 4096 + h * 128 + lane], o1 = GO[(size_t)tok * 4096 + h * 128 + 64 + lane];
        const float rs = rsqrtf(wave_sum(o0 * o0 + o1 * o1) * (1.f / 128.f) + 1e-6f);
        const size_t prow = (size_t)(NTP + tok) * P_LD + C_ZG + h * 128;
        MIX[tiled_off(NTP + tok, 4096 + h * 128 + lane, MIXW)] = f2bf(o0 * rs * p.gdn_norm_w[lane] * silu_f(bf2f(P[prow + lane])));
        MIX[tiled_off(NTP + tok, 4096 + h * 128 + 64 + lane, MIXW)] = f2bf(o1 * rs * p.gdn_norm_w[64 + lane] * silu_f(bf2f(P[prow + 64 + lane])));
    }
}

__device__ __forceinline__ void phase_ln(const Params& p) {
    const float* R = (const float*)(p.ws + OFF_R);
    const int lane = threadIdx.x & 63, gw = blockIdx.x * 8 + (threadIdx.x >> 6), nw = gridDim.x * 8;
    for (int row = gw; row < NTOK; row += nw) {
        const float* rr = R + (size_t)row * DM;
        f32x4 v[16]; float sum = 0.f;
        if (row < NTP) {
#pragma unroll
            for (int i = 0; i < 16; ++i) v[i] = *(const f32x4*)(rr + (i * 64 + lane) * 4);
        } else {
            const float* xr = p.x_sample + (size_t)(row - NTP) * DM; const float* pr = (const float*)(p.ws + OFF_RPART) + (size_t)(row - NTP) * DM;
#pragma unroll
            for (int i = 0; i < 16; ++i) v[i] = ALPHA * *(const f32x4*)(xr + (i * 64 + lane) * 4);
#pragma unroll 1
            for (int ks = 0; ks < 16; ++ks) {
#pragma unroll
                for (int i = 0; i < 16; ++i) v[i] += *(const f32x4*)(pr + (size_t)ks * NTS * DM + (i * 64 + lane) * 4); }
        }
#pragma unroll
        for (int i = 0; i < 16; ++i) sum += v[i][0] + v[i][1] + v[i][2] + v[i][3];
        const float mu = wave_sum(sum) * (1.f / 4096.f);
        float sq = 0.f;
#pragma unroll
        for (int i = 0; i < 16; ++i) { v[i] = v[i] - mu; sq += v[i][0] * v[i][0] + v[i][1] * v[i][1] + v[i][2] * v[i][2] + v[i][3] * v[i][3]; }
        const float rs = rsqrtf(wave_sum(sq) * (1.f / 4096.f) + 1e-5f);
        float* o = p.out + (row < NTP ? O_YP + (size_t)row * DM : O_YS + (size_t)(row - NTP) * DM);
#pragma unroll
        for (int i = 0; i < 16; ++i) { const int c = (i * 64 + lane) * 4; const f32x4 gg = *(const f32x4*)(p.ln_g + c), bb = *(const f32x4*)(p.ln_b + c);
            *(f32x4*)(o + c) = v[i] * rs * gg + bb; }
    }
}

template <int PH>
__global__ __launch_bounds__(512, 2) void mk_fwd(Params p) {
    extern __shared__ __attribute__((aligned(16))) unsigned char smem[];
    LAS unsigned char* lds = (LAS unsigned char*)smem;
    XcdBarrier bar;
    if (PH < 0) {
        if (threadIdx.x == 0) *(LAS u32x4*)(lds + LDS_MISC) = (u32x4){0u, 0u, 0u, 0u};
        __syncthreads();
        bar = xcd_barrier_post((unsigned*)(p.ws + OFF_BAR), (volatile LAS unsigned*)(lds + LDS_MISC));
    }
    if (PH < 0 || PH == 0) { phase_convert(p, lds); if (PROBE_REP == 1) { __syncthreads(); phase_convert(p, lds); } }
    if (PH < 0) xcd_barrier(bar);
    if (PH < 0 || PH == 1) {
        pg8::Gemm g{(const bf16_t*)(p.ws + OFF_XB), (const bf16_t*)(p.ws + OFF_WB), MPAD, NPAD, DM};
        pg8::StaticOrder S; S.init(MPAD, NPAD, (int)gridDim.x, (int)blockIdx.x, true);
        pg8::EpiProj E{(bf16_t*)(p.ws + OFF_P), (float*)(p.ws + OFF_G32)};
        pg8::gemm_phase<pg8::EpiProj, pg8::StaticOrder, true, true>(lds, g, S, E);
        if (PROBE_REP == 2) { __syncthreads(); pg8::gemm_phase<pg8::EpiProj, pg8::StaticOrder, true, true>(lds, g, S, E); }
    }
    if (PH < 0) xcd_barrier(bar);
    if (PH < 0 || PH == 2) { phase_sample_front(p); if (PH < 0) xcd_barrier(bar); else __syncthreads(); phase_scan(p, lds); if (PROBE_REP == 3) phase_scan(p, lds, QCTR_WORD + 64, 0); if (PROBE_REP == 4) phase_scan(p, lds, QCTR_WORD + 64, N_GDN_P + N_SSD_P); if (PROBE_REP == 6) phase_scan(p, lds, QCTR_WORD + 64, 0, N_GDN_P); if (PROBE_REP == 7) phase_scan(p, lds, QCTR_WORD + 64, N_GDN_P, N_GDN_P + N_SSD_P); }
    if (PH < 0) xcd_barrier(bar);
    if (PH < 0 || PH == 3) phase_ssdnorm(p);
    if (PH < 0) xcd_barrier(bar);
    if (PH < 0 || PH == 4) {
        phase_outproj_sample(p, lds);
        pg8::Gemm g{(const bf16_t*)(p.ws + OFF_MIX), (const bf16_t*)(p.ws + OFF_WOB), NTP, DM, MIXW};
        pg8::StaticOrder S; S.init(NTP, DM, (int)gridDim.x, (int)blockIdx.x);
        pg8::EpiOut E{(float*)(p.ws + OFF_R), p.x_prompt, p.x_sample};
        pg8::gemm_phase<pg8::EpiOut, pg8::StaticOrder, true, true>(lds, g, S, E);
        if (PROBE_REP == 5) { __syncthreads(); pg8::gemm_phase<pg8::EpiOut, pg8::StaticOrder, true, true>(lds, g, S, E); }
    }
    if (PH < 0) xcd_barrier(bar);
    if (PH < 0 || PH == 5) phase_ln(p);
}

template <int PH> static void launch_phase(const Params& p, int grid, hipStream_t stream) {
    static bool attr = false;
    if (!attr) { (void)hipFuncSetAttribute((const void*)mk_fwd<PH>, hipFuncAttributeMaxDynamicSharedMemorySize, LDS_BYTES); attr = true; }
    hipLaunchKernelGGL((mk_fwd<PH>), dim3(grid), dim3(512), LDS_BYTES, stream, p);
}

extern "C" void kernel_launch(void* const* d_in, const int* in_sizes, int n_in, void* d_out, int out_size, void* d_ws, size_t ws_size, hipStream_t stream) {
    (void)in_sizes; (void)n_in; (void)out_size;
    if (ws_size < WS_END) { fprintf(stderr, "workspace too small: %zu < %zu\n", ws_size, (size_t)WS_END); return; }
    Params p{};
    p.x_prompt = (const float*)d_in[0]; p.x_sample = (const float*)d_in[1]; p.state_ssd = (const float*)d_in[2]; p.state_ssd_conv = (const float*)d_in[3];
    p.state_gdn = (const float*)d_in[4]; p.state_gdn_conv = (const float*)d_in[5]; p.w_in = (const float*)d_in[6]; p.ssd_conv_w = (const float*)d_in[7];
    p.ssd_conv_b = (const float*)d_in[8]; p.ssd_dt_bias = (const float*)d_in[9]; p.ssd_a_log = (const float*)d_in[10]; p.ssd_d = (const float*)d_in[11];
    p.ssd_norm_w = (const float*)d_in[12]; p.gdn_conv_w = (const float*)d_in[13]; p.gdn_dt_bias = (const float*)d_in[14]; p.gdn_a_log = (const float*)d_in[15];
    p.gdn_norm_w = (const float*)d_in[16]; p.w_out = (const float*)d_in[17]; p.ln_g = (const float*)d_in[18]; p.ln_b = (const float*)d_in[19];
    p.out = (float*)d_out; p.ws = (unsigned char*)d_ws;
    static int grid = 0;
    if (!grid) { int dev = 0, cus = 0; (void)hipGetDevice(&dev); (void)hipDeviceGetAttribute(&cus, hipDeviceAttributeMultiprocessorCount, dev); grid = cus > 0 ? cus : 256; }
    (void)hipMemsetAsync(d_ws, 0, 16384, stream);
#if MK_FUSED
    launch_phase<-1>(p, grid, stream);
#else
    launch_phase<0>(p, grid, stream); launch_phase<1>(p, grid, stream); launch_phase<2>(p, grid, stream);
    launch_phase<3>(p, grid, stream); launch_phase<4>(p, grid, stream); launch_phase<5>(p, grid, stream);
#endif
}
```

Baseline: 2.926 ms.

## Permute LDS K-layout for single-load MFMA fragments and hoist loads in chunk scans

Measured after the change: 2.872 ms. No clear change (-1.9%).

```diff
diff --git a/kernel.hip b/kernel.hip
--- a/kernel.hip
+++ b/kernel.hip
@@ -478,6 +478,8 @@
 #define LDP(base, off) __builtin_bit_cast(bf16x8, (u32x4){(*(const LAS u32x2*)((base) + (off)))[0], (*(const LAS u32x2*)((base) + (off)))[1], (*(const LAS u32x2*)((base) + (off) + 16))[0], (*(const LAS u32x2*)((base) + (off) + 16))[1]})
 __device__ __forceinline__ float blo(unsigned v) { return __uint_as_float(v << 16); }
 __device__ __forceinline__ float bhi(unsigned v) { return __uint_as_float(v & 0xffff0000u); }
+__device__ __forceinline__ int kperm(int c) { return (c & ~31) | (((c >> 2) & 3) << 3) | (((c >> 4) & 1) << 2) | (c & 3); }
+#define LDQ(base, off) (*(const LAS bf16x8*)((base) + (off)))
 __device__ __forceinline__ void dma_raw(LAS unsigned char* lds_raw, const bf16_t* P, const bf16_t* zsrc, const size_t rowbase, const int t0, const int c0, const int c1, const int c2, const int w, const int lane) {
 #pragma unroll
     for (int kk = 0; kk < 7; ++kk) {
@@ -488,6 +490,16 @@
         __builtin_amdgcn_global_load_lds((const unsigned*)(src + (lane & 15) * 8), (LAS unsigned*)(lds_raw + k * 1024), 16, 0, 0);
     }
 }
+__device__ __forceinline__ void dma_offsets(unsigned (&doff)[7], const int c0, const int c1, const int c2, const int w, const int lane) {
+#pragma unroll
+    for (int kk = 0; kk < 7; ++kk) { int k = w + 8 * kk; k = k > 50 ? 50 : k; int seg = 4 * k + (lane >> 4); seg = seg > 200 ? 200 : seg; const int row = seg / 3, sec = seg - row * 3;
+        doff[kk] = (unsigned)((row * P_LD + (sec == 0 ? c0 : (sec == 1 ? c1 : c2)) + (lane & 15) * 8) * 2); }
+}
+__device__ __forceinline__ void dma_fast(LAS unsigned char* lds_raw, const char* base, const unsigned (&doff)[7], const int w) {
+#pragma unroll
+    for (int kk = 0; kk < 7; ++kk) { int k = w + 8 * kk; k = k > 50 ? 50 : k;
+        __builtin_amdgcn_global_load_lds((const unsigned*)(base + doff[kk]), (LAS unsigned*)(lds_raw + k * 1024), 16, 0, 0); }
+}
 __device__ __forceinline__ float reduce16(float (&v)[16], const int lane) {
 #pragma unroll
     for (int i = 0; i < 8; ++i) { const bool up = (lane & 32) != 0; const float send = up ? v[i] : v[i + 8], keep = up ? v[i + 8] : v[i]; v[i] = keep + __shfl_xor(send, 32); }
@@ -501,7 +513,7 @@
 }
 
 constexpr int GL_RAW = 0, GL_QA = 52224, GL_KA = 69632, GL_OB = GL_KA  , GL_KAT = 87040, GL_WL = 105472, GL_AB = 122880, GL_QK = 132096,
-              GL_ADT = 141312, GL_TF = 145408, GL_TOK = 147456, GL_SSQ = 148480, GL_LAST = 148992, GL_WTS = 149056, GL_TOK2 = 155200;
+              GL_ADT = 141312, GL_TF = 145408, GL_TOK = 147456, GL_SSQ = 148480, GL_LAST = 148992, GL_WTS = 149056, GL_TOK2 = 155200, GL_NW = 156224;
 __device__ __forceinline__ void gdn_chunk_item(const Params& p, LAS unsigned char* lds, const int b, const int h) {
     const bf16_t* P = (const bf16_t*)(p.ws + OFF_P); const float* G = (const float*)(p.ws + OFF_G32); bf16_t* MIX = (bf16_t*)(p.ws + OFF_MIX);
     const bf16_t* zsrc = (const bf16_t*)(p.ws + OFF_XB) + (size_t)NTOK * DM;
@@ -512,12 +524,16 @@
 #pragma unroll
     for (int j = 0; j < 8; ++j) Sacc[j] = (f32x4){0.f, 0.f, 0.f, 0.f};
     float g_araw = 0.f, g_braw = 0.f;
+    unsigned doff[7];
     {
         const int tid = opaque_tid(), lane = tid & 63, w = __builtin_amdgcn_readfirstlane(tid >> 6);
+        dma_offsets(doff, c0, c1, c2, w, lane);
         for (int i = tid; i < (9216 * 2) / 4; i += 512) ((LAS unsigned*)(lds + GL_AB))[i] = 0u;
         for (int i = tid; i < 1536; i += 512) { const int j = i / 384, cc = i - j * 384; ((LAS float*)(lds + GL_WTS))[i] = p.gdn_conv_w[j * 12288 + (cc >> 7) * 4096 + h * 128 + (cc & 127)]; }
+        if (tid < 128) ((LAS float*)(lds + GL_NW))[tid] = p.gdn_norm_w[tid];
+        if (w == 0) { g_araw = G[(rowbase + lane) * G_LD + 96 + h]; g_braw = G[(rowbase + lane) * G_LD + 64 + h]; }
+        asm volatile("" : "+v"(g_araw), "+v"(g_braw));
         dma_raw(lds + GL_RAW, P, zsrc, rowbase, 0, c0, c1, c2, w, lane);
-        if (w == 0) { g_araw = G[(rowbase + lane) * G_LD + 96 + h]; g_braw = G[(rowbase + lane) * G_LD + 64 + h]; }
     }
 #pragma unroll 1
     for (int c = 0; c < 32; ++c) {
@@ -542,13 +558,15 @@
                     const float a0 = silu_f(wj[0][0] * x0[t] + wj[1][0] * x0[t + 1] + wj[2][0] * x0[t + 2] + wj[3][0] * x0[t + 3]);
                     const float a1 = silu_f(wj[0][1] * x1[t] + wj[1][1] * x1[t + 1] + wj[2][1] * x1[t + 2] + wj[3][1] * x1[t + 3]);
                     ssv[2 * t + sec] = a0 * a0 + a1 * a1; pk[t] = pk_bf16(a0, a1);
-                    *(LAS unsigned*)(lds + (sec == 0 ? GL_QA : GL_KA) + ((8 * w + t) * 136 + 2 * lane) * 2) = pk[t];
+                    *(LAS unsigned*)(lds + (sec == 0 ? GL_QA : GL_KA) + ((8 * w + t) * 136 + kperm(2 * lane)) * 2) = pk[t];
                 }
                 if (sec == 1) {
                     u32x4 ke, ko;
 #pragma unroll
                     for (int t2 = 0; t2 < 4; ++t2) { ke[t2] = (pk[2 * t2] & 0xffffu) | (pk[2 * t2 + 1] << 16); ko[t2] = (pk[2 * t2] >> 16) | (pk[2 * t2 + 1] & 0xffff0000u); }
-                    *(LAS u32x4*)(lds + GL_KAT + ((2 * lane) * 72 + 8 * w) * 2) = ke; *(LAS u32x4*)(lds + GL_KAT + ((2 * lane + 1) * 72 + 8 * w) * 2) = ko;
+                    const int tp = kperm(8 * w);
+                    LAS unsigned char* k0 = lds + GL_KAT + ((2 * lane) * 72 + tp) * 2; LAS unsigned char* k1 = k0 + 144;
+                    *(LAS u32x2*)k0 = (u32x2){ke[0], ke[1]}; *(LAS u32x2*)(k0 + 16) = (u32x2){ke[2], ke[3]}; *(LAS u32x2*)k1 = (u32x2){ko[0], ko[1]}; *(LAS u32x2*)(k1 + 16) = (u32x2){ko[2], ko[3]};
                 }
             }
             const float tot = reduce16(ssv, lane);
@@ -567,16 +585,23 @@
             if ((tid >> 6) == 0) {
                 const LAS float* ssq = (const LAS float*)(lds + GL_SSQ);
                 float cs = Aneg * softplus_f(g_araw + dtb); const float beta = sigmoid_f(g_braw);
-                if (c < 31) { const size_t row = rowbase + t0 + 64 + lane; g_araw = G[row * G_LD + 96 + h]; g_braw = G[row * G_LD + 64 + h]; }
 #pragma unroll
                 for (int d = 1; d < 64; d <<= 1) { const float n = __shfl_up(cs, d); if (lane >= d) cs += n; }
                 f32x4 tv; tv[0] = rsqrtf(ssq[lane * 2] + 1e-6f) * 0.08838834764831845f; tv[1] = rsqrtf(ssq[lane * 2 + 1] + 1e-6f); tv[2] = beta; tv[3] = cs;
                 ((LAS f32x4*)(lds + GL_TOK))[lane] = tv; if (lane == 63) *(LAS float*)(lds + GL_LAST) = cs;
                 const float lastv = __shfl(cs, 63), ec = __expf(cs);
-                ((LAS f32x4*)(lds + GL_TOK2))[lane] = (f32x4){tv[0] * ec, tv[1] * __expf(lastv - cs), beta, tv[1] * beta * ec};
+                ((LAS f32x2v*)(lds + GL_TOK2))[lane] = (f32x2v){beta, tv[1] * beta * ec};
+                ((LAS f32x2v*)(lds + GL_TOK2 + 512))[lane] = (f32x2v){tv[0] * ec, tv[1] * __expf(lastv - cs)};
             }
         }
         BAR_LDS();
+        u32x4 zreg[2];
+        {
+            const int tid = opaque_tid(), lane = tid & 63;
+#pragma unroll
+            for (int it = 0; it < 2; ++it) { const int idx = tid + it * 512; zreg[it] = *(const u32x4*)(P + (rowbase + t0 + (idx >> 4)) * P_LD + C_ZG + h * 128 + (idx & 15) * 8); }
+            if ((tid >> 6) == 0 && c < 31) { const size_t row = rowbase + t0 + 64 + lane; g_araw = G[row * G_LD + 96 + h]; g_braw = G[row * G_LD + 64 + h]; }
+        }
         {
             const int tid = opaque_tid(), w = tid >> 6, lane = tid & 63, r = lane & 15, q = lane >> 4;
 #pragma unroll 1
@@ -593,7 +618,7 @@
 #pragma unroll
                 for (int reg = 0; reg < 4; ++reg) { const int t = ti * 16 + 4 * q + reg; const f32x4 tt = tq[reg]; const float dec = __expf(tt[3] - ts[3]);
                     val[reg] = isQK ? (s <= t ? acc[reg] * tt[0] * ts[1] * dec : 0.f) : (s < t ? -(acc[reg] * tt[1] * ts[1] * tt[2] * dec) : 0.f); }
-                LAS bf16_t* dst = (LAS bf16_t*)(lds + (isQK ? GL_QK : GL_AB)) + (ti * 16 + 4 * q) * 72 + s;
+                LAS bf16_t* dst = (LAS bf16_t*)(lds + (isQK ? GL_QK : GL_AB)) + (ti * 16 + 4 * q) * 72 + kperm(s);
                 const bool diagKK = (!isQK) && (ti == si);
 #pragma unroll
                 for (int reg = 0; reg < 4; ++reg) dst[reg * 72] = diagKK ? (bf16_t)0 : (bf16_t)(pk_bf16(val[reg], 0.f) & 0xffffu);
@@ -620,83 +645,134 @@
         f32x4 U[4];
         {
             const int tid = opaque_tid(), w = tid >> 6, lane = tid & 63, r = lane & 15, q = lane >> 4, E = w * 16 + r;
-            const LAS f32x4* tq = (const LAS f32x4*)(lds + GL_TOK2) + 4 * q;
-            const LAS bf16_t* RvE = (const LAS bf16_t*)(lds + GL_RAW) + ((4 * q) * 3 + 2) * 128 + E; const LAS bf16_t* KaE = (const LAS bf16_t*)(lds + GL_KA) + (4 * q) * 136 + E;
-            const LAS bf16_t* AbR = (const LAS bf16_t*)(lds + GL_AB) + r * 72 + 4 * q;
+            const LAS f32x2v* tq = (const LAS f32x2v*)(lds + GL_TOK2) + 4 * q;
+            const LAS bf16_t* RvE = (const LAS bf16_t*)(lds + GL_RAW) + ((4 * q) * 3 + 2) * 128 + E; const LAS bf16_t* KaE = (const LAS bf16_t*)(lds + GL_KA) + (4 * q) * 136 + kperm(E);
+            const LAS bf16_t* AbR = (const LAS bf16_t*)(lds + GL_AB) + r * 72 + 8 * q;
             const LAS u32x2* TfL = (const LAS u32x2*)(lds + GL_TF) + lane;
-            LAS bf16_t* WlE = (LAS bf16_t*)(lds + GL_WL) + (4 * q) * 136 + E;
+            LAS bf16_t* WlE = (LAS bf16_t*)(lds + GL_WL) + (4 * q) * 136 + kperm(E);
             const LAS float* wv = (const LAS float*)(lds + GL_WTS) + 256 + E;
             const float w0 = wv[0], w1 = wv[384], w2 = wv[768], w3 = wv[1152];
+            float xr[4][7], ka[4][4]; f32x2v t3[4][4]; bf16x8 af[4]; u32x2 tf[4];
+#pragma unroll
+            for (int i = 0; i < 4; ++i) {
+#pragma unroll
+                for (int k = 0; k < 7; ++k) xr[i][k] = bf2f(RvE[(16 * i + k) * 384]);
+#pragma unroll
+                for (int reg = 0; reg < 4; ++reg) { ka[i][reg] = bf2f(KaE[(16 * i + reg) * 136]); t3[i][reg] = tq[16 * i + reg]; }
+                tf[i] = TfL[i * 64];
+            }
+            af[0] = LDQ(AbR, 16 * 72); af[1] = LDQ(AbR, 32 * 72); af[2] = LDQ(AbR, 48 * 72); af[3] = LDQ(AbR, 48 * 72 + 32);
+            __builtin_amdgcn_sched_barrier(0);
+            f32x4 au[4], aw[4];
+#pragma unroll
+            for (int i = 0; i < 4; ++i)
+#pragma unroll
+                for (int reg = 0; reg < 4; ++reg) { au[i][reg] = silu_f(w0 * xr[i][reg] + w1 * xr[i][reg + 1] + w2 * xr[i][reg + 2] + w3 * xr[i][reg + 3]) * t3[i][reg][0]; aw[i][reg] = ka[i][reg] * t3[i][reg][1]; }
             u32x4 XU[2], XW[2];
             XU[0] = XU[1] = XW[0] = XW[1] = (u32x4){0u, 0u, 0u, 0u};
+            const f32x4 z4 = (f32x4){0.f, 0.f, 0.f, 0.f};
 #pragma unroll
             for (int i = 0; i < 4; ++i) {
-                f32x4 au, aw; float xr[7];
-#pragma unroll
-                for (int k = 0; k < 7; ++k) xr[k] = bf2f(RvE[(16 * i + k) * 384]);
-#pragma unroll
-                for (int reg = 0; reg < 4; ++reg) { const f32x4 tt = tq[16 * i + reg];
-                    au[reg] = silu_f(w0 * xr[reg] + w1 * xr[reg + 1] + w2 * xr[reg + 2] + w3 * xr[reg + 3]) * tt[2]; aw[reg] = bf2f(KaE[(16 * i + reg) * 136]) * tt[3]; }
-                if (i >= 1) { const bf16x8 a = LDP(AbR, 16 * i * 72); au = MFMA16(a, __builtin_bit_cast(bf16x8, XU[0]), au); aw = MFMA16(a, __builtin_bit_cast(bf16x8, XW[0]), aw); }
-                if (i == 3) { const bf16x8 a = LDP(AbR, 48 * 72 + 32); au = MFMA16(a, __builtin_bit_cast(bf16x8, XU[1]), au); aw = MFMA16(a, __builtin_bit_cast(bf16x8, XW[1]), aw); }
-                const u32x2 tf = TfL[i * 64]; const u32x4 ta = (u32x4){tf[0], tf[1], 0u, 0u};
-                const u32x4 yu = (u32x4){pk_bf16(au[0], au[1]), pk_bf16(au[2], au[3]), 0u, 0u}, yw = (u32x4){pk_bf16(aw[0], aw[1]), pk_bf16(aw[2], aw[3]), 0u, 0u};
-                const f32x4 z4 = (f32x4){0.f, 0.f, 0.f, 0.f};
+                f32x4 cu = au[i], cw = aw[i];
+                if (i >= 1) { cu = MFMA16(af[i - 1], __builtin_bit_cast(bf16x8, XU[0]), cu); cw = MFMA16(af[i - 1], __builtin_bit_cast(bf16x8, XW[0]), cw); }
+                if (i == 3) { cu = MFMA16(af[3], __builtin_bit_cast(bf16x8, XU[1]), cu); cw = MFMA16(af[3], __builtin_bit_cast(bf16x8, XW[1]), cw); }
+                const u32x4 ta = (u32x4){tf[i][0], tf[i][1], 0u, 0u};
+                const u32x4 yu = (u32x4){pk_bf16(cu[0], cu[1]), pk_bf16(cu[2], cu[3]), 0u, 0u}, yw = (u32x4){pk_bf16(cw[0], cw[1]), pk_bf16(cw[2], cw[3]), 0u, 0u};
                 const f32x4 xu = MFMA16(__builtin_bit_cast(bf16x8, ta), __builtin_bit_cast(bf16x8, yu), z4), xw = MFMA16(__builtin_bit_cast(bf16x8, ta), __builtin_bit_cast(bf16x8, yw), z4);
                 U[i] = xu;
                 XU[i >> 1][2 * (i & 1)] = pk_bf16(xu[0], xu[1]); XU[i >> 1][2 * (i & 1) + 1] = pk_bf16(xu[2], xu[3]);
-                XW[i >> 1][2 * (i & 1)] = pk_bf16(xw[0], xw[1]); XW[i >> 1][2 * (i & 1) + 1] = pk_bf16(xw[2], xw[3]);
-#pragma unroll
-                for (int reg = 0; reg < 4; ++reg) WlE[(16 * i + reg) * 136] = (bf16_t)(pk_bf16(-xw[reg], 0.f) & 0xffffu);
+                const unsigned n01 = pk_bf16(-xw[0], -xw[1]), n23 = pk_bf16(-xw[2], -xw[3]);
+                XW[i >> 1][2 * (i & 1)] = n01 ^ 0x80008000u; XW[i >> 1][2 * (i & 1) + 1] = n23 ^ 0x80008000u;
+                WlE[(16 * i + 0) * 136] = (bf16_t)(n01 & 0xffffu); WlE[(16 * i + 1) * 136] = (bf16_t)(n01 >> 16); WlE[(16 * i + 2) * 136] = (bf16_t)(n23 & 0xffffu); WlE[(16 * i + 3) * 136] = (bf16_t)(n23 >> 16);
             }
         }
+        asm volatile("" : "+v"(zreg[0]), "+v"(zreg[1]), "+v"(g_araw), "+v"(g_braw));
         BAR_LDS();
-        u32x4 zreg[2];
-        {
-            const int tid = opaque_tid(), lane = tid & 63, w = __builtin_amdgcn_readfirstlane(tid >> 6);
-#pragma unroll
-            for (int it = 0; it < 2; ++it) { const int idx = tid + it * 512; zreg[it] = *(const u32x4*)(P + (rowbase + t0 + (idx >> 4)) * P_LD + C_ZG + h * 128 + (idx & 15) * 8); }
-            if (c < 31) dma_raw(lds + GL_RAW, P, zsrc, rowbase, t0 + 64, c0, c1, c2, w, lane);
+        {
+            const int tid = opaque_tid(), w = __builtin_amdgcn_readfirstlane(tid >> 6);
+            dma_fast(lds + GL_RAW, (const char*)(P + (rowbase + (c < 31 ? t0 + 61 : t0 - 3)) * P_LD), doff, w);
         }
         {
             const int tid = opaque_tid(), w = tid >> 6, lane = tid & 63, r = lane & 15, q = lane >> 4, E = w * 16 + r;
-            const LAS f32x4* tq = (const LAS f32x4*)(lds + GL_TOK2) + 4 * q;
-            const LAS bf16_t* WlR = (const LAS bf16_t*)(lds + GL_WL) + r * 136 + 4 * q; const LAS bf16_t* QaR = (const LAS bf16_t*)(lds + GL_QA) + r * 136 + 4 * q;
-            const LAS bf16_t* QkR = (const LAS bf16_t*)(lds + GL_QK) + r * 72 + 4 * q; const LAS bf16_t* KtR = (const LAS bf16_t*)(lds + GL_KAT) + r * 72 + 4 * q;
+            const LAS f32x2v* tq = (const LAS f32x2v*)(lds + GL_TOK2 + 512) + 4 * q;
+            const LAS bf16_t* WlR = (const LAS bf16_t*)(lds + GL_WL) + r * 136 + 8 * q; const LAS bf16_t* QaR = (const LAS bf16_t*)(lds + GL_QA) + r * 136 + 8 * q;
+            const LAS bf16_t* QkR = (const LAS bf16_t*)(lds + GL_QK) + r * 72 + 8 * q; const LAS bf16_t* KtR = (const LAS bf16_t*)(lds + GL_KAT) + r * 72 + 8 * q;
             LAS bf16_t* obE = (LAS bf16_t*)(lds + GL_OB) + (4 * q) * 136 + E;
+#define SCHED_B() __builtin_amdgcn_sched_barrier(0)
+            bf16x8 fa[8], fb[8];
+#pragma unroll
+            for (int x = 0; x < 8; ++x) fa[x] = LDQ(WlR, 16 * (x >> 2) * 136 + 32 * (x & 3));
+            SCHED_B();
+#pragma unroll
+            for (int x = 0; x < 8; ++x) fb[x] = LDQ(WlR, 16 * (2 + (x >> 2)) * 136 + 32 * (x & 3));
             bf16x8 Sb[4];
 #pragma unroll
             for (int kp = 0; kp < 4; ++kp) Sb[kp] = pack2(Sacc[2 * kp], Sacc[2 * kp + 1]);
-            const float last = *(const LAS float*)(lds + GL_LAST);
-            f32x4 vn[4], oo[4], vs[4];
-#pragma unroll
-            for (int i = 0; i < 4; ++i) { f32x4 acc = U[i];
-#pragma unroll
-                for (int kp = 0; kp < 4; ++kp) acc = MFMA16(LDP(WlR, 16 * i * 136 + 32 * kp), Sb[kp], acc);
+            f32x2v t4[4][4];
+#pragma unroll
+            for (int i = 0; i < 4; ++i)
+#pragma unroll
+                for (int reg = 0; reg < 4; ++reg) t4[i][reg] = tq[16 * i + reg];
+            const float el = __expf(*(const LAS float*)(lds + GL_LAST));
+            SCHED_B();
+            f32x4 vn[4], oo[4];
+#pragma unroll
+            for (int i = 0; i < 2; ++i) { f32x4 acc = U[i];
+#pragma unroll
+                for (int kp = 0; kp < 4; ++kp) acc = MFMA16(fa[4 * i + kp], Sb[kp], acc);
                 vn[i] = acc; }
-#pragma unroll
-            for (int i = 0; i < 4; ++i) { f32x4 acc = (f32x4){0.f, 0.f, 0.f, 0.f};
-#pragma unroll
-                for (int kp = 0; kp < 4; ++kp) acc = MFMA16(LDP(QaR, 16 * i * 136 + 32 * kp), Sb[kp], acc);
-#pragma unroll
-                for (int reg = 0; reg < 4; ++reg) { const f32x4 tt = tq[16 * i + reg]; acc[reg] *= tt[0]; vs[i][reg] = vn[i][reg] * tt[1]; }
+            SCHED_B();
+#pragma unroll
+            for (int x = 0; x < 8; ++x) fa[x] = LDQ(QaR, 16 * (x >> 2) * 136 + 32 * (x & 3));
+            SCHED_B();
+#pragma unroll
+            for (int i = 0; i < 2; ++i) { f32x4 acc = U[2 + i];
+#pragma unroll
+                for (int kp = 0; kp < 4; ++kp) acc = MFMA16(fb[4 * i + kp], Sb[kp], acc);
+                vn[2 + i] = acc; }
+            SCHED_B();
+#pragma unroll
+            for (int x = 0; x < 8; ++x) fb[x] = LDQ(QaR, 16 * (2 + (x >> 2)) * 136 + 32 * (x & 3));
+            SCHED_B();
+#pragma unroll
+            for (int i = 0; i < 2; ++i) { f32x4 acc = (f32x4){0.f, 0.f, 0.f, 0.f};
+#pragma unroll
+                for (int kp = 0; kp < 4; ++kp) acc = MFMA16(fa[4 * i + kp], Sb[kp], acc);
                 oo[i] = acc; }
+            SCHED_B();
+            fa[0] = LDQ(QkR, 0); fa[1] = LDQ(QkR, 16 * 72); fa[2] = LDQ(QkR, 32 * 72); fa[3] = LDQ(QkR, 32 * 72 + 32); fa[4] = LDQ(QkR, 48 * 72); fa[5] = LDQ(QkR, 48 * 72 + 32);
+            SCHED_B();
+#pragma unroll
+            for (int i = 0; i < 2; ++i) { f32x4 acc = (f32x4){0.f, 0.f, 0.f, 0.f};
+#pragma unroll
+                for (int kp = 0; kp < 4; ++kp) acc = MFMA16(fb[4 * i + kp], Sb[kp], acc);
+                oo[2 + i] = acc; }
+            f32x4 vs[4];
+#pragma unroll
+            for (int i = 0; i < 4; ++i)
+#pragma unroll
+                for (int reg = 0; reg < 4; ++reg) { oo[i][reg] *= t4[i][reg][0]; vs[i][reg] = vn[i][reg] * t4[i][reg][1]; }
             bf16x8 Vn[2], Vs[2];
             Vn[0] = pack2(vn[0], vn[1]); Vn[1] = pack2(vn[2], vn[3]); Vs[0] = pack2(vs[0], vs[1]); Vs[1] = pack2(vs[2], vs[3]);
-#pragma unroll
-            for (int i = 0; i < 4; ++i) {
-                oo[i] = MFMA16(LDP(QkR, 16 * i * 72), Vn[0], oo[i]);
-                if (i >= 2) oo[i] = MFMA16(LDP(QkR, 16 * i * 72 + 32), Vn[1], oo[i]);
-            }
-            const float el = __expf(last);
-#pragma unroll
-            for (int j = 0; j < 8; ++j) { f32x4 acc = Sacc[j] * el;
-                acc = MFMA16(LDP(KtR, 16 * j * 72), Vs[0], acc); acc = MFMA16(LDP(KtR, 16 * j * 72 + 32), Vs[1], acc);
-                Sacc[j] = acc; }
-#pragma unroll
-            for (int i = 0; i < 4; ++i)
-#pragma unroll
-                for (int reg = 0; reg < 4; ++reg) obE[(16 * i + reg) * 136] = (bf16_t)(pk_bf16(oo[i][reg], 0.f) & 0xffffu);
+            SCHED_B();
+#pragma unroll
+            for (int x = 0; x < 8; ++x) fb[x] = LDQ(KtR, 16 * (x >> 1) * 72 + 32 * (x & 1));
+            SCHED_B();
+            oo[0] = MFMA16(fa[0], Vn[0], oo[0]); oo[1] = MFMA16(fa[1], Vn[0], oo[1]);
+            oo[2] = MFMA16(fa[2], Vn[0], oo[2]); oo[2] = MFMA16(fa[3], Vn[1], oo[2]);
+            oo[3] = MFMA16(fa[4], Vn[0], oo[3]); oo[3] = MFMA16(fa[5], Vn[1], oo[3]);
+            SCHED_B();
+#pragma unroll
+            for (int x = 0; x < 8; ++x) fa[x] = LDQ(KtR, 16 * (4 + (x >> 1)) * 72 + 32 * (x & 1));
+            SCHED_B();
+#pragma unroll
+            for (int j = 0; j < 4; ++j) { f32x4 acc = Sacc[j] * el; acc = MFMA16(fb[2 * j], Vs[0], acc); acc = MFMA16(fb[2 * j + 1], Vs[1], acc); Sacc[j] = acc; }
+#pragma unroll
+            for (int i = 0; i < 4; ++i) { const unsigned o01 = pk_bf16(oo[i][0], oo[i][1]), o23 = pk_bf16(oo[i][2], oo[i][3]);
+                obE[(16 * i + 0) * 136] = (bf16_t)(o01 & 0xffffu); obE[(16 * i + 1) * 136] = (bf16_t)(o01 >> 16); obE[(16 * i + 2) * 136] = (bf16_t)(o23 & 0xffffu); obE[(16 * i + 3) * 136] = (bf16_t)(o23 >> 16); }
+            SCHED_B();
+#pragma unroll
+            for (int j = 0; j < 4; ++j) { f32x4 acc = Sacc[4 + j] * el; acc = MFMA16(fa[2 * j], Vs[0], acc); acc = MFMA16(fa[2 * j + 1], Vs[1], acc); Sacc[4 + j] = acc; }
         }
         BAR_LDS();
         {
@@ -712,7 +788,7 @@
                 for (int k = 0; k < 8; ++k) ss += o[k] * o[k];
                 ss += __shfl_xor(ss, 1); ss += __shfl_xor(ss, 2); ss += __shfl_xor(ss, 4); ss += __shfl_xor(ss, 8);
                 const float rs = rsqrtf(ss * (1.f / 128.f) + 1e-6f);
-                const f32x4 n0 = *(const f32x4*)(p.gdn_norm_w + e8), n1 = *(const f32x4*)(p.gdn_norm_w + e8 + 4);
+                const f32x4 n0 = *(const LAS f32x4*)(lds + GL_NW + e8 * 4), n1 = *(const LAS f32x4*)(lds + GL_NW + e8 * 4 + 16);
                 u32x4 res;
 #pragma unroll
                 for (int k = 0; k < 4; ++k) { const float za = blo(zreg[it][k]), zb = bhi(zreg[it][k]); const float na = k < 2 ? n0[2 * k] : n1[2 * k - 4], nb = k < 2 ? n0[2 * k + 1] : n1[2 * k - 3];
@@ -720,6 +796,7 @@
                 *(u32x4*)(MIX + tiled_off((int)(rowbase + t0 + t), 4096 + h * 128 + e8, MIXW)) = res; }
         }
     }
+    WAIT_VM0();
     {
         const int tid = opaque_tid(), w = tid >> 6, lane = tid & 63, r = lane & 15, q = lane >> 4, E = w * 16 + r;
         float* So = p.out + O_GDN_P + (size_t)(b * 32 + h) * 16384 + (4 * q) * 128 + E;
@@ -740,20 +817,31 @@
     f32x4 Hacc[8];
 #pragma unroll
     for (int j = 0; j < 8; ++j) Hacc[j] = (f32x4){0.f, 0.f, 0.f, 0.f};
-    float g_dtraw = 0.f, g_A = 0.f, g_dtb = 0.f;
+    float g_dtraw = 0.f, g_A = 0.f, g_dtb = 0.f, g_D = 0.f, g_dtnext = 0.f;
+    unsigned doff[7];
     {
         const int tid = opaque_tid(), lane = tid & 63, w = __builtin_amdgcn_readfirstlane(tid >> 6);
+        dma_offsets(doff, c0, c1, c2, w, lane);
         for (int i = tid; i < 1536 + 384; i += 512) {
             const int j = i / 384, cc = i - j * 384, sec = cc >> 7, col = cc & 127, ch = sec == 0 ? h0 * 64 + col : (sec == 1 ? 4096 + g * 128 + col : 5120 + g * 128 + col);
             if (j < 4) ((LAS float*)(lds + SL_WTS))[i] = p.ssd_conv_w[j * 6144 + ch]; else ((LAS float*)(lds + SL_BIAS))[cc] = p.ssd_conv_b[ch]; }
+        if (w < 2) { const int hh = h0 + w; g_dtraw = G[(rowbase + lane) * G_LD + hh]; g_A = -expf(p.ssd_a_log[hh]); g_dtb = p.ssd_dt_bias[hh]; }
+        g_D = p.ssd_d[h0 + (w >> 2)];
+        asm volatile("" : "+v"(g_dtraw), "+v"(g_A), "+v"(g_dtb), "+v"(g_D));
         dma_raw(lds + SL_RAW, P, zsrc, rowbase, 0, c0, c1, c2, w, lane);
-        if (w < 2) { const int hh = h0 + w; g_dtraw = G[(rowbase + lane) * G_LD + hh]; g_A = -expf(p.ssd_a_log[hh]); g_dtb = p.ssd_dt_bias[hh]; }
     }
 #pragma unroll 1
     for (int c = 0; c < 32; ++c) {
         const int t0 = c * 64;
-        if (c == 0) WAIT_VM0(); else asm volatile("s_waitcnt vmcnt(6)" ::: "memory");
+        if (c == 0) WAIT_VM0(); else asm volatile("s_waitcnt vmcnt(4)" ::: "memory");
         BAR_LDS();
+        u32x4 zreg[2];
+        {
+            const int tid = opaque_tid(), lane = tid & 63, w = tid >> 6;
+#pragma unroll
+            for (int it = 0; it < 2; ++it) { const int idx = tid + it * 512; zreg[it] = *(const u32x4*)(P + (rowbase + t0 + (idx >> 4)) * P_LD + C_ZS + h0 * 64 + (idx & 15) * 8); }
+            if (w < 2 && c < 31) g_dtnext = G[(rowbase + t0 + 64 + lane) * G_LD + h0 + w];
+        }
         {
             const int tid = opaque_tid(), lane = tid & 63, w = tid >> 6;
             const LAS unsigned char* rawl = lds + SL_RAW + (8 * w) * 768 + lane * 4; const LAS float* wts = (const LAS float*)(lds + SL_WTS) + 2 * lane; const LAS float* bia = (const LAS float*)(lds + SL_BIAS) + 2 * lane;
@@ -772,7 +860,7 @@
                     const float a0 = silu_f(bj[0] + wj[0][0] * x0[t] + wj[1][0] * x0[t + 1] + wj[2][0] * x0[t + 2] + wj[3][0] * x0[t + 3]);
                     const float a1 = silu_f(bj[1] + wj[0][1] * x1[t] + wj[1][1] * x1[t + 1] + wj[2][1] * x1[t + 2] + wj[3][1] * x1[t + 3]);
                     pk[t] = pk_bf16(a0, a1);
-                    if (sec >= 1) *(LAS unsigned*)(lds + (sec == 1 ? SL_BA : SL_CA) + ((8 * w + t) * 136 + 2 * lane) * 2) = pk[t];
+                    if (sec >= 1) *(LAS unsigned*)(lds + (sec == 1 ? SL_BA : SL_CA) + ((8 * w + t) * 136 + kperm(2 * lane)) * 2) = pk[t];
                 }
                 if (sec <= 1) {
                     u32x4 ke, ko;
@@ -790,13 +878,13 @@
                         *(f32x2v*)(convout + j * 6144 + (sec == 0 ? h0 * 64 : (sec == 1 ? 4096 + g * 128 : 5120 + g * 128))) = (f32x2v){blo(u), bhi(u)}; } }
             }
         }
+        asm volatile("" : "+v"(zreg[0]), "+v"(zreg[1]), "+v"(g_dtnext));
         BAR_LDS();
         {
             const int tid = opaque_tid(), lane = tid & 63, r = lane & 15, q = lane >> 4, w = __builtin_amdgcn_readfirstlane(tid >> 6);
-            if (c < 31) dma_raw(lds + SL_RAW, P, zsrc, rowbase, t0 + 64, c0, c1, c2, w, lane);
+            dma_fast(lds + SL_RAW, (const char*)(P + (rowbase + (c < 31 ? t0 + 61 : t0 - 3)) * P_LD), doff, w);
             if (w < 2) {
-                const float dt = softplus_f(g_dtraw + g_dtb);
-                if (c < 31) g_dtraw = G[(rowbase + t0 + 64 + lane) * G_LD + h0 + w];
+                const float dt = softplus_f(g_dtraw + g_dtb); g_dtraw = g_dtnext;
                 float cs = g_A * dt;
 #pragma unroll
                 for (int d = 1; d < 64; d <<= 1) { const float n = __shfl_up(cs, d); if (lane >= d) cs += n; }
@@ -817,18 +905,12 @@
             }
         }
         BAR_LDS();
-        u32x4 zreg[2];
-        {
-            const int tid = opaque_tid();
-#pragma unroll
-            for (int it = 0; it < 2; ++it) { const int idx = tid + it * 512; zreg[it] = *(const u32x4*)(P + (rowbase + t0 + (idx >> 4)) * P_LD + C_ZS + h0 * 64 + (idx & 15) * 8); }
-        }
         {
             const int tid = opaque_tid(), w = tid >> 6, lane = tid & 63, r = lane & 15, q = lane >> 4, hl = w >> 2, Pc = (w & 3) * 16 + r;
-            const float Dh = p.ssd_d[h0 + hl];
+            const float Dh = g_D;
             const LAS f32x4* tk = (const LAS f32x4*)(lds + SL_TOK) + hl * 64; const float last = ((const LAS float*)(lds + SL_LAST))[hl];
             const LAS bf16_t* XsP = (const LAS bf16_t*)(lds + SL_XST) + (hl * 64 + Pc) * 72;
-            const LAS bf16_t* CaR = (const LAS bf16_t*)(lds + SL_CA) + r * 136 + 4 * q; const LAS bf16_t* CbR = (const LAS bf16_t*)(lds + SL_CB) + r * 72 + 8 * q;
+            const LAS bf16_t* CaR = (const LAS bf16_t*)(lds + SL_CA) + r * 136 + 8 * q; const LAS bf16_t* CbR = (const LAS bf16_t*)(lds + SL_CB) + r * 72 + 8 * q;
             const LAS bf16_t* BtR = (const LAS bf16_t*)(lds + SL_BAT) + r * 72 + 8 * q;
             LAS bf16_t* ybE = (LAS bf16_t*)(lds + SL_YB) + (4 * q) * 136 + hl * 64 + Pc;
             bf16x8 Hb[4];
@@ -846,7 +928,7 @@
             for (int i = 0; i < 4; ++i) {
                 f32x4 acc = (f32x4){0.f, 0.f, 0.f, 0.f};
 #pragma unroll
-                for (int kp = 0; kp < 4; ++kp) acc = MFMA16(LDP(CaR, 16 * i * 136 + 32 * kp), Hb[kp], acc);
+                for (int kp = 0; kp < 4; ++kp) acc = MFMA16(LDQ(CaR, 16 * i * 136 + 32 * kp), Hb[kp], acc);
 #pragma unroll
                 for (int reg = 0; reg < 4; ++reg) acc[reg] *= tk[16 * i + 4 * q + reg][2];
                 const int t = 16 * i + r; const float cum_t = tk[t][1];
@@ -882,6 +964,7 @@
                 float* up = Uo + (rowbase + t0 + t) * DM + h0 * 64 + e8; *(f32x4*)up = o0; *(f32x4*)(up + 4) = o1; }
         }
     }
+    WAIT_VM0();
     {
         const int tid = opaque_tid(), w = tid >> 6, lane = tid & 63, r = lane & 15, q = lane >> 4, hl = w >> 2, Pc = (w & 3) * 16 + r;
         float* Ho = p.out + O_SSD_P + ((size_t)(b * 64 + h0 + hl) * 64 + Pc) * 128 + 4 * q;
```
